# Kernel tuning notes

Hardware: AMD Instinct MI355X
Metric: run time of the kernel (lower is better)

Reference implementation:

```python
"""Hybrid decoder trunk: 4 layers, each with parallel head groups (Hymba-style).

Each layer computes
  h = RMSNorm(x)
  [q|k|v|z|xBC|dt] = h @ W_in                       (one combined input projection)
  attention group : QK-norm + stick-breaking attention (strictly causal, no positional encoding)
  SSD group       : causal depthwise conv + SiLU on x/B/C, Mamba-2 SSD chunked scan, SiLU(z) gate, group RMSNorm
  x = x + concat(attn_out, ssd_out) @ W_out          (one output projection)
  x = x + SwiGLU(RMSNorm(x))

Input  x: (BATCH, SEQ, D_MODEL) float32; per-layer parameters stacked on a leading DEPTH axis.
Output  : (BATCH, SEQ, D_MODEL).
"""
import math
import jax, jax.numpy as jnp
from jax import lax

D_MODEL = 2048
BATCH = 16
SEQ = 2048
DEPTH = 4

D_MIX = D_MODEL
ATT_WIDTH = D_MIX // 2
SSM_WIDTH = D_MIX - ATT_WIDTH
ATT_HEAD_DIM = 128
ATT_HEADS = ATT_WIDTH // ATT_HEAD_DIM
ATT_BLOCK = 128
SSM_HEAD_DIM = 64
SSM_HEADS = SSM_WIDTH // SSM_HEAD_DIM
SSM_GROUPS = 2
SSM_HEADS_PER_GROUP = SSM_HEADS // SSM_GROUPS
SSM_STATE = 128
CONV_WIDTH = 4
CONV_DIM = SSM_WIDTH + 2 * SSM_GROUPS * SSM_STATE
SSD_CHUNK = 128
D_FF = -(-8 * D_MODEL // (3 * 256)) * 256
IN_DIM = 3 * ATT_WIDTH + SSM_WIDTH + CONV_DIM + SSM_HEADS
EPS = 1e-6


def rmsnorm(x, g):
    xf = x.astype(jnp.float32)
    y = xf * lax.rsqrt(jnp.mean(xf * xf, axis=-1, keepdims=True) + EPS)
    return (y * g.astype(jnp.float32)).astype(x.dtype)


def stick_breaking_attention(q, k, v):
    bsz, s, h, dh = q.shape
    nb = s // ATT_BLOCK
    scale = dh ** -0.5
    qf = q.astype(jnp.float32).transpose(0, 2, 1, 3)
    kf = k.astype(jnp.float32).transpose(0, 2, 1, 3)
    vf = v.astype(jnp.float32).transpose(0, 2, 1, 3)
    q_blocks = qf.reshape(bsz, h, nb, ATT_BLOCK, dh).transpose(2, 0, 1, 3, 4)
    key_pos = jnp.arange(s)

    def one_block(args):
        qb, blk = args
        z = jnp.einsum('bhqd,bhkd->bhqk', qb, kf) * scale
        query_pos = blk * ATT_BLOCK + jnp.arange(ATT_BLOCK)
        mask = key_pos[None, :] < query_pos[:, None]
        log_beta = jax.nn.log_sigmoid(z)
        log_remain = jnp.where(mask, log_beta - z, 0.0)
        later = lax.cumsum(log_remain, axis=3, reverse=True) - log_remain
        weights = jnp.where(mask, jnp.exp(log_beta + later), 0.0)
        return jnp.einsum('bhqk,bhkd->bhqd', weights, vf)

    out = lax.map(one_block, (q_blocks, jnp.arange(nb)))
    out = out.transpose(1, 0, 3, 2, 4).reshape(bsz, s, h, dh)
    return out.astype(q.dtype)


def causal_depthwise_conv(u, w, bias):
    s = u.shape[1]
    up = jnp.pad(u, ((0, 0), (CONV_WIDTH - 1, 0), (0, 0)))
    out = bias
    for i in range(CONV_WIDTH):
        out = out + up[:, i:i + s] * w[i]
    return out


def ssd_chunked(x, dt, a, b_in, c_in, d_skip):
    bsz, s, h, p = x.shape
    nc = s // SSD_CHUNK
    g, hg, n = SSM_GROUPS, SSM_HEADS_PER_GROUP, SSM_STATE
    xf = x.astype(jnp.float32)
    dtf = dt.astype(jnp.float32)
    xdt = (xf * dtf[..., None]).reshape(bsz, nc, SSD_CHUNK, g, hg, p)
    bc = b_in.astype(jnp.float32).reshape(bsz, nc, SSD_CHUNK, g, n)
    cc = c_in.astype(jnp.float32).reshape(bsz, nc, SSD_CHUNK, g, n)
    da = (dtf * a.astype(jnp.float32)).reshape(bsz, nc, SSD_CHUNK, g, hg)
    a_cum = jnp.cumsum(da, axis=2)
    pos = jnp.arange(SSD_CHUNK)
    causal = (pos[:, None] >= pos[None, :])[:, :, None, None]
    seg = a_cum[:, :, :, None] - a_cum[:, :, None, :]
    decay = jnp.exp(jnp.where(causal, seg, -jnp.inf))
    cb = jnp.einsum('bclgn,bcsgn->bclsg', cc, bc)
    y_diag = jnp.einsum('bclsg,bclsgi,bcsgip->bclgip', cb, decay, xdt)
    decay_to_end = jnp.exp(a_cum[:, :, -1:] - a_cum)
    states = jnp.einsum('bcsgn,bcsgi,bcsgip->bcgipn', bc, decay_to_end, xdt)
    chunk_decay = jnp.exp(a_cum[:, :, -1])

    def step(h_prev, inp):
        st, dec = inp
        return h_prev * dec[..., None, None] + st, h_prev

    h0 = jnp.zeros((bsz, g, hg, p, n), jnp.float32)
    _, h_in = lax.scan(step, h0, (states.transpose(1, 0, 2, 3, 4, 5), chunk_decay.transpose(1, 0, 2, 3)))
    h_in = h_in.transpose(1, 0, 2, 3, 4, 5)
    y_off = jnp.einsum('bclgn,bcgipn,bclgi->bclgip', cc, h_in, jnp.exp(a_cum))
    y = (y_diag + y_off).reshape(bsz, s, h, p) + xf * d_skip.astype(jnp.float32)[:, None]
    return y


def hybrid_layer(x, norm_mix, w_in, q_gain, k_gain, conv_w, conv_b, dt_bias, a_log, d_skip,
                 attn_out_gain, ssm_out_gain, w_out, norm_ffn, w_gate, w_up, w_down):
    bsz, s, _ = x.shape
    h = rmsnorm(x, norm_mix)
    proj = h @ w_in
    splits = [ATT_WIDTH, 2 * ATT_WIDTH, 3 * ATT_WIDTH, 3 * ATT_WIDTH + SSM_WIDTH,
              3 * ATT_WIDTH + SSM_WIDTH + CONV_DIM]
    q, k, v, z, xbc, dt = jnp.split(proj, splits, axis=-1)

    q = rmsnorm(q.reshape(bsz, s, ATT_HEADS, ATT_HEAD_DIM), q_gain)
    k = rmsnorm(k.reshape(bsz, s, ATT_HEADS, ATT_HEAD_DIM), k_gain)
    v = v.reshape(bsz, s, ATT_HEADS, ATT_HEAD_DIM)
    o_att = stick_breaking_attention(q, k, v).reshape(bsz, s, ATT_WIDTH)
    o_att = rmsnorm(o_att, attn_out_gain)

    xbc = jax.nn.silu(causal_depthwise_conv(xbc, conv_w, conv_b))
    xs, bm, cm = jnp.split(xbc, [SSM_WIDTH, SSM_WIDTH + SSM_GROUPS * SSM_STATE], axis=-1)
    dt = jax.nn.softplus(dt.astype(jnp.float32) + dt_bias.astype(jnp.float32))
    a = -jnp.exp(a_log.astype(jnp.float32))
    y = ssd_chunked(xs.reshape(bsz, s, SSM_HEADS, SSM_HEAD_DIM), dt, a,
                    bm.reshape(bsz, s, SSM_GROUPS, SSM_STATE),
                    cm.reshape(bsz, s, SSM_GROUPS, SSM_STATE), d_skip)
    y = y.reshape(bsz, s, SSM_WIDTH) * jax.nn.silu(z.astype(jnp.float32))
    yg = y.reshape(bsz, s, SSM_GROUPS, SSM_WIDTH // SSM_GROUPS)
    yg = yg * lax.rsqrt(jnp.mean(yg * yg, axis=-1, keepdims=True) + EPS)
    o_ssm = (yg.reshape(bsz, s, SSM_WIDTH) * ssm_out_gain.astype(jnp.float32)).astype(x.dtype)

    x = x + jnp.concatenate([o_att, o_ssm], axis=-1) @ w_out

    h = rmsnorm(x, norm_ffn)
    x = x + (jax.nn.silu(h @ w_gate) * (h @ w_up)) @ w_down
    return x


def setup_inputs(seed: int = 0) -> dict:
    key = jax.random.key(seed)
    ks = jax.random.split(key, 18)
    f32 = jnp.float32

    def normal(k, shape, scale):
        return jax.random.normal(k, shape, f32) * scale

    x = normal(ks[0], (BATCH, SEQ, D_MODEL), 1.0)
    norm_mix = 1.0 + normal(ks[1], (DEPTH, D_MODEL), 0.02)
    w_in = normal(ks[2], (DEPTH, D_MODEL, IN_DIM), D_MODEL ** -0.5)
    q_gain = 1.0 + normal(ks[3], (DEPTH, ATT_HEAD_DIM), 0.02)
    k_gain = 1.0 + normal(ks[4], (DEPTH, ATT_HEAD_DIM), 0.02)
    conv_w = normal(ks[5], (DEPTH, CONV_WIDTH, CONV_DIM), CONV_WIDTH ** -0.5)
    conv_b = normal(ks[6], (DEPTH, CONV_DIM), 0.01)
    dt0 = jnp.exp(jax.random.uniform(ks[7], (DEPTH, SSM_HEADS), f32, math.log(1e-3), math.log(1e-1)))
    dt_bias = dt0 + jnp.log(-jnp.expm1(-dt0))
    a_log = jnp.log(jax.random.uniform(ks[8], (DEPTH, SSM_HEADS), f32, 1.0, 16.0))
    d_skip = 1.0 + normal(ks[9], (DEPTH, SSM_HEADS), 0.02)
    attn_out_gain = 1.0 + normal(ks[10], (DEPTH, ATT_WIDTH), 0.02)
    ssm_out_gain = 1.0 + normal(ks[11], (DEPTH, SSM_WIDTH), 0.02)
    w_out = normal(ks[12], (DEPTH, D_MIX, D_MODEL), D_MIX ** -0.5)
    norm_ffn = 1.0 + normal(ks[13], (DEPTH, D_MODEL), 0.02)
    w_gate = normal(ks[14], (DEPTH, D_MODEL, D_FF), D_MODEL ** -0.5)
    w_up = normal(ks[15], (DEPTH, D_MODEL, D_FF), D_MODEL ** -0.5)
    w_down = normal(ks[16], (DEPTH, D_FF, D_MODEL), D_FF ** -0.5)
    return {'x': x, 'norm_mix': norm_mix, 'w_in': w_in, 'q_gain': q_gain, 'k_gain': k_gain,
            'conv_w': conv_w, 'conv_b': conv_b, 'dt_bias': dt_bias, 'a_log': a_log, 'd_skip': d_skip,
            'attn_out_gain': attn_out_gain, 'ssm_out_gain': ssm_out_gain, 'w_out': w_out,
            'norm_ffn': norm_ffn, 'w_gate': w_gate, 'w_up': w_up, 'w_down': w_down}


def reference(x, norm_mix, w_in, q_gain, k_gain, conv_w, conv_b, dt_bias, a_log, d_skip,
              attn_out_gain, ssm_out_gain, w_out, norm_ffn, w_gate, w_up, w_down):
    for i in range(DEPTH):
        x = hybrid_layer(x, norm_mix[i], w_in[i], q_gain[i], k_gain[i], conv_w[i], conv_b[i],
                         dt_bias[i], a_log[i], d_skip[i], attn_out_gain[i], ssm_out_gain[i],
                         w_out[i], norm_ffn[i], w_gate[i], w_up[i], w_down[i])
    return x
```

## Files before the change

kernel.hip:

```cpp
#include <hip/hip_runtime.h>
#include <cstdio>
#include <cstdint>
namespace pg8 {
#define PG8_LAS __attribute__((address_space(3)))
typedef unsigned short bf16_t;
typedef short bf16x8 __attribute__((ext_vector_type(8)));
typedef float f32x4 __attribute__((ext_vector_type(4)));
typedef unsigned u32x4 __attribute__((ext_vector_type(4)));
constexpr int BM = 256, BK = 64, HALF = 128, HTB = HALF * BK * 2  , STAGE_BYTES = 8 * HTB, NXCD = 8, WGM = 8;

__host__ __device__ __forceinline__ int lds_byte(int r, int c) { const int st = (r >> 4) * 2 + (c >> 5), rr = r & 15, cc = c & 31, ob = rr * 64 + cc * 2; return st * 1024 + (ob ^ (((ob >> 9) & 1) << 5)); }
__host__ __device__ __forceinline__ void stage_rc(int b, int& R, int& C) { const int st = b / 1024, sb = b % 1024, swz = sb ^ (((sb >> 9) & 1) << 5); R = (st >> 1) * 16 + swz / 64; C = (st & 1) * 32 + (swz % 64) / 2; }
__host__ __device__ __forceinline__ int perm32(int rho) { const int n = rho >> 4, i = rho & 15; return 8 * (i >> 2) + 4 * n + (i & 3); }

struct Unit { int pm, pn, seg; };
struct Gemm { const bf16_t* A; const bf16_t* Bt; int M, N, K, lda, ldb; };

struct StaticOrder {
    int nM, nN, nwg, G, c, wgm;
    __host__ __device__ void init(int M, int N, int G_, int c_, int wgm_ = WGM) { nM = M / BM; nN = N / BM; nwg = nM * nN; G = G_; c = c_; wgm = wgm_; }
    __host__ __device__ bool next(int i, Unit& u) const {
        const long L = (long)i * G + c; if (L >= nwg) return false;
        int wgid = (int)L; { const int q = nwg / NXCD, r = nwg % NXCD, xcd = wgid % NXCD, off = wgid / NXCD; wgid = (xcd < r ? xcd * (q + 1) : r * (q + 1) + (xcd - r) * q) + off; }
        const int nig = wgm * nN, gid = wgid / nig, fm = gid * wgm, gsz = (nM - fm) < wgm ? (nM - fm) : wgm;
        u.pm = fm + ((wgid % nig) % gsz); u.pn = (wgid % nig) / gsz; u.seg = 0; return true;
    }
    static constexpr bool KSEG = false;
    __host__ __device__ int kt0(const Unit&) const { return 0; }
    __host__ __device__ int nkt(const Unit&, int ntK) const { return ntK; }
    __host__ __device__ bool fresh(const Unit&) const { return true; }
    __device__ __forceinline__ void a_ready(const Unit&) const {}
    __device__ __forceinline__ void done(const Unit&) const {}
};
struct KSegOrder : StaticOrder {
    static constexpr bool KSEG = true;
    __host__ __device__ bool next(int i, Unit& u) const { if (!StaticOrder::next(i / 3, u)) return false; u.seg = i % 3; return true; }
    __host__ __device__ int kt0(const Unit& u) const { return u.seg == 0 ? 0 : (u.seg == 1 ? 16 : 24); }
    __host__ __device__ int nkt(const Unit& u, int) const { return u.seg == 0 ? 16 : 8; }
    __host__ __device__ bool fresh(const Unit& u) const { return u.seg == 0; }
};

__device__ __forceinline__ unsigned cvt_pk_bf16(float lo, float hi) { unsigned r; asm volatile("v_cvt_pk_bf16_f32 %0, %1, %2" : "=v"(r) : "v"(lo), "v"(hi)); return r; }
constexpr float RMS_EPS = 1e-6f;
__device__ __forceinline__ float row_sumsq32(const float* ssq, int row) { const f32x4* p = (const f32x4*)(ssq + (size_t)row * 32); float s = 0.f;
#pragma unroll
    for (int i = 0; i < 8; ++i) { const f32x4 v = p[i]; s += (v[0] + v[1]) + (v[2] + v[3]); }
    return s; }
__device__ __forceinline__ float row_rstd(const float* ssq, int row, float inv_n) { return 1.0f / sqrtf(row_sumsq32(ssq, row) * inv_n + RMS_EPS); }
__device__ __forceinline__ float silu_f(float v) { return v * __builtin_amdgcn_rcpf(1.0f + __expf(-v)); }

constexpr float QSCALE = 0.08838834764831845f * 1.4426950408889634f;
struct EpiProj {
    static constexpr bool PERM = true, AFTER_DRAIN = false, RESCALE = false;
    bf16_t* O; int ldc; const float* ssq; float inv_n; const PG8_LAS float* gains; PG8_LAS float* xch; const PG8_LAS float* tbl; int gid0; size_t toff;
    __device__ __forceinline__ float rstd_of(const Unit& u, int rloc, int row) const { return tbl[(((u.pm >> 3) - gid0) & 3) * 256 + rloc]; }
    __device__ __forceinline__ void operator()(const f32x4 (&acc)[2][2][4][2], const Unit& u, int wr, int wc, int fr, int fq) const {
        asm volatile("" : "+v"(fr), "+v"(fq));
        const int row0 = u.pm * BM + wr * 64 + fr, col0 = u.pn * BM + wc * 32 + 8 * fq;
        bf16_t* const Ob = O + (size_t)(u.pm >> 4) * toff;
        if (u.pn < 8) {
#pragma unroll
            for (int ai = 0; ai < 2; ++ai)
#pragma unroll
                for (int m = 0; m < 4; ++m) { const int rloc = ai * HALF + wr * 64 + m * 16 + fr;
#pragma unroll
                    for (int bj = 0; bj < 2; ++bj) { const f32x4 a = acc[ai][bj][m][0], b = acc[ai][bj][m][1];
                        float ss = ((a[0] * a[0] + a[1] * a[1]) + (a[2] * a[2] + a[3] * a[3])) + ((b[0] * b[0] + b[1] * b[1]) + (b[2] * b[2] + b[3] * b[3]));
                        ss += __shfl_xor(ss, 16); ss += __shfl_xor(ss, 32);
                        if (fq == 0) xch[(rloc * 2 + bj) * 4 + wc] = ss; } }
            asm volatile("s_waitcnt lgkmcnt(0)" ::: "memory"); __builtin_amdgcn_s_barrier(); asm volatile("" ::: "memory");
            const PG8_LAS float* gp = gains + ((u.pn < 4) ? 0 : 128) + wc * 32 + 8 * fq;
            const f32x4 g0 = *(const PG8_LAS f32x4*)gp, g1 = *(const PG8_LAS f32x4*)(gp + 4);
#pragma unroll
            for (int ai = 0; ai < 2; ++ai)
#pragma unroll
                for (int m = 0; m < 4; ++m) { const int rloc = ai * HALF + wr * 64 + m * 16 + fr, row = row0 + ai * HALF + m * 16; const float rs = rstd_of(u, rloc, row);
                    bf16_t* rowp = Ob + (size_t)row * ldc + col0;
#pragma unroll
                    for (int bj = 0; bj < 2; ++bj) { const f32x4 p = *(const PG8_LAS f32x4*)(xch + (rloc * 2 + bj) * 4); const float tot = (p[0] + p[1]) + (p[2] + p[3]);
                        const float hr = rs / sqrtf(tot * rs * rs * (1.0f / 128.0f) + RMS_EPS);
                        const f32x4 v0 = acc[ai][bj][m][0] * hr * g0, v1 = acc[ai][bj][m][1] * hr * g1;
                        u32x4 w; w.x = cvt_pk_bf16(v0[0], v0[1]); w.y = cvt_pk_bf16(v0[2], v0[3]); w.z = cvt_pk_bf16(v1[0], v1[1]); w.w = cvt_pk_bf16(v1[2], v1[3]);
                        *(u32x4*)(rowp + bj * HALF) = w; } }
        } else if (u.pn >= 12 && u.pn < 16) {
#pragma unroll
        for (int ai = 0; ai < 2; ++ai)
#pragma unroll
            for (int m = 0; m < 4; ++m) { const int row = row0 + ai * HALF + m * 16; const float rs = rstd_of(u, ai * HALF + wr * 64 + m * 16 + fr, row);
                bf16_t* rowp = Ob + (size_t)row * ldc + col0;
#pragma unroll
                for (int bj = 0; bj < 2; ++bj) { f32x4 v0 = acc[ai][bj][m][0] * rs, v1 = acc[ai][bj][m][1] * rs;
#pragma unroll
                    for (int j = 0; j < 4; ++j) { v0[j] = v0[j] * __builtin_amdgcn_rcpf(1.0f + __expf(-v0[j])); v1[j] = v1[j] * __builtin_amdgcn_rcpf(1.0f + __expf(-v1[j])); }
                    u32x4 w; w.x = cvt_pk_bf16(v0[0], v0[1]); w.y = cvt_pk_bf16(v0[2], v0[3]); w.z = cvt_pk_bf16(v1[0], v1[1]); w.w = cvt_pk_bf16(v1[2], v1[3]);
                    *(u32x4*)(rowp + bj * HALF) = w; } }
        } else {
#pragma unroll
        for (int ai = 0; ai < 2; ++ai)
#pragma unroll
            for (int m = 0; m < 4; ++m) { const int row = row0 + ai * HALF + m * 16; const float rs = rstd_of(u, ai * HALF + wr * 64 + m * 16 + fr, row);
                bf16_t* rowp = Ob + (size_t)row * ldc + col0;
#pragma unroll
                for (int bj = 0; bj < 2; ++bj) { const f32x4 v0 = acc[ai][bj][m][0] * rs, v1 = acc[ai][bj][m][1] * rs;
                    u32x4 w; w.x = cvt_pk_bf16(v0[0], v0[1]); w.y = cvt_pk_bf16(v0[2], v0[3]); w.z = cvt_pk_bf16(v1[0], v1[1]); w.w = cvt_pk_bf16(v1[2], v1[3]);
                    *(u32x4*)(rowp + bj * HALF) = w; } }
        }
    }
};
struct EpiSwiGLU {
    static constexpr bool PERM = true, AFTER_DRAIN = false, RESCALE = false;
    bf16_t* O; int ldc; const float* ssq; float inv_n; const PG8_LAS float* tbl; int gid0;
    __device__ __forceinline__ void operator()(const f32x4 (&acc)[2][2][4][2], const Unit& u, int wr, int wc, int fr, int fq) const {
        asm volatile("" : "+v"(fr), "+v"(fq));
        const int row0 = u.pm * BM + wr * 64 + fr, col0 = u.pn * HALF + wc * 32 + 8 * fq;
#pragma unroll
        for (int ai = 0; ai < 2; ++ai)
#pragma unroll
            for (int m = 0; m < 4; ++m) { const int row = row0 + ai * HALF + m * 16; const float rs = tbl[(((u.pm >> 3) - gid0) & 3) * 256 + ai * HALF + wr * 64 + m * 16 + fr];
                const f32x4 g0 = acc[ai][0][m][0] * rs, g1 = acc[ai][0][m][1] * rs, u0 = acc[ai][1][m][0] * rs, u1 = acc[ai][1][m][1] * rs;
                float h[8];
#pragma unroll
                for (int j = 0; j < 4; ++j) { h[j] = silu_f(g0[j]) * u0[j]; h[4 + j] = silu_f(g1[j]) * u1[j]; }
                u32x4 w; w.x = cvt_pk_bf16(h[0], h[1]); w.y = cvt_pk_bf16(h[2], h[3]); w.z = cvt_pk_bf16(h[4], h[5]); w.w = cvt_pk_bf16(h[6], h[7]);
                *(u32x4*)(O + (size_t)row * ldc + col0) = w; }
    }
};
template <bool RS> struct EpiResid {
    static constexpr bool PERM = true, AFTER_DRAIN = false, RESCALE = false;
    const bf16_t* xbi; bf16_t* xb; float* outf; float* ssq_out; int ldc; int final_f32; const PG8_LAS float* ftab;
    __device__ __forceinline__ void mid(f32x4 (&acc)[2][2][4][2], const Unit& u, int wr, int fr) const {
        asm volatile("" : "+v"(fr));
        const PG8_LAS float* f = ftab + ((u.pm >> 2) & 3) * 768 + u.seg * 256 + wr * 64 + fr;
#pragma unroll
        for (int ai = 0; ai < 2; ++ai)
#pragma unroll
            for (int m = 0; m < 4; ++m) { const float sc = f[ai * HALF + m * 16];
#pragma unroll
                for (int bj = 0; bj < 2; ++bj)
#pragma unroll
                    for (int n = 0; n < 2; ++n) acc[ai][bj][m][n] = acc[ai][bj][m][n] * sc; }
    }
    __device__ __forceinline__ void operator()(const f32x4 (&acc)[2][2][4][2], const Unit& u, int wr, int wc, int fr, int fq) const {
        asm volatile("" : "+v"(fr), "+v"(fq));
        const int row0 = u.pm * BM + wr * 64 + fr, col0 = u.pn * BM + wc * 32 + 8 * fq;
#pragma unroll
        for (int ai = 0; ai < 2; ++ai) {
            u32x4 xv[4][2];
#pragma unroll
            for (int m = 0; m < 4; ++m)
#pragma unroll
                for (int bj = 0; bj < 2; ++bj) xv[m][bj] = *(const u32x4*)(xbi + (size_t)(row0 + ai * HALF + m * 16) * ldc + col0 + bj * HALF);
#pragma unroll
            for (int m = 0; m < 4; ++m) { const int row = row0 + ai * HALF + m * 16; float s = 0.f;
                const float s3 = RS ? ftab[((u.pm >> 2) & 3) * 768 + 512 + ai * HALF + wr * 64 + m * 16 + fr] : 1.0f;
#pragma unroll
                for (int bj = 0; bj < 2; ++bj) { const size_t off = (size_t)row * ldc + col0 + bj * HALF; const u32x4 xw = xv[m][bj];
                    f32x4 a0, a1;
                    a0[0] = __builtin_bit_cast(float, xw.x << 16); a0[1] = __builtin_bit_cast(float, xw.x & 0xffff0000u); a0[2] = __builtin_bit_cast(float, xw.y << 16); a0[3] = __builtin_bit_cast(float, xw.y & 0xffff0000u);
                    a1[0] = __builtin_bit_cast(float, xw.z << 16); a1[1] = __builtin_bit_cast(float, xw.z & 0xffff0000u); a1[2] = __builtin_bit_cast(float, xw.w << 16); a1[3] = __builtin_bit_cast(float, xw.w & 0xffff0000u);
                    a0 = a0 + acc[ai][bj][m][0] * s3; a1 = a1 + acc[ai][bj][m][1] * s3;
                    s += (a0[0] * a0[0] + a0[1] * a0[1]) + (a0[2] * a0[2] + a0[3] * a0[3]) + (a1[0] * a1[0] + a1[1] * a1[1]) + (a1[2] * a1[2] + a1[3] * a1[3]);
                    if (final_f32) { *(f32x4*)(outf + off) = a0; *(f32x4*)(outf + off + 4) = a1; }
                    else { u32x4 w; w.x = cvt_pk_bf16(a0[0], a0[1]); w.y = cvt_pk_bf16(a0[2], a0[3]); w.z = cvt_pk_bf16(a1[0], a1[1]); w.w = cvt_pk_bf16(a1[2], a1[3]); *(u32x4*)(xb + off) = w; } }
                s += __shfl_xor(s, 16); s += __shfl_xor(s, 32);
                if (fq == 0) ssq_out[(size_t)row * 32 + u.pn * 4 + wc] = s; }
        }
    }
};

template <class Epi, class Sched, bool ALIGN_EPI = false, bool SP2 = false>
__device__ __forceinline__ void gemm_phase(PG8_LAS unsigned char* lds, const Gemm g, const Sched& S, const Epi& E, const int wave_id) {
    int tid_ = threadIdx.x; asm volatile("" : "+v"(tid_));
    const int tid = tid_, wid = __builtin_amdgcn_readfirstlane(tid >> 6), lane = tid & 63, wr = wid >> 2, wc = wid & 3, fr = lane & 15, fq = lane >> 4;
    const int K = g.K, ntK = K / BK;
    unsigned voffA[2], voffB[2];
#pragma unroll
    for (int i = 0; i < 2; ++i) { int R, C; stage_rc(tid * 16 + i * 8192, R, C); const int Rb = Epi::PERM ? ((R & ~31) + perm32(R & 31)) : R;
        voffA[i] = (unsigned)(R * g.lda + C) * 2u; voffB[i] = (unsigned)(Rb * g.ldb + C) * 2u; }
    const size_t kstep = (size_t)(BK * 2);
    const size_t hstepA = (size_t)HALF * g.lda * 2, hstepB = (size_t)HALF * g.ldb * 2;
    const size_t tstepA = 2 * hstepA, tstepB = 2 * hstepB;
    const unsigned ldsw = (unsigned)wid * 1024u;
    const int aoff = lds_byte(wr * 64 + fr, fq * 8), boff = lds_byte(wc * 32 + fr, fq * 8);
#define PG8_SA(b, h) (((b) * 2 + (h)) * HTB)
#define PG8_SB(b, h) ((4 + (b) * 2 + (h)) * HTB)
#define PG8_STAGE(bufoff, gbase, voff) do { _Pragma("unroll") for (int _i = 0; _i < 2; ++_i) \
        __builtin_amdgcn_global_load_lds((const unsigned*)((const char*)(gbase) + (voff)[_i]), (PG8_LAS unsigned*)(lds + (bufoff) + ldsw + _i * 8192), 16, 0, 0); } while (0)
#define PG8_LDA(dst, b, h) do { _Pragma("unroll") for (int m = 0; m < 4; ++m) _Pragma("unroll") for (int k = 0; k < 2; ++k) dst[m][k] = *(const PG8_LAS bf16x8*)(lds + PG8_SA(b, h) + aoff + m * 2048 + k * 1024); } while (0)
#define PG8_LDB(dst, b, h) do { _Pragma("unroll") for (int n = 0; n < 2; ++n) _Pragma("unroll") for (int k = 0; k < 2; ++k) dst[n][k] = *(const PG8_LAS bf16x8*)(lds + PG8_SB(b, h) + boff + n * 2048 + k * 1024); } while (0)
#define PG8_MMA(ai, bj, At, Bt) do { __builtin_amdgcn_s_setprio(1); _Pragma("unroll") for (int m = 0; m < 4; ++m) _Pragma("unroll") for (int n = 0; n < 2; ++n) _Pragma("unroll") for (int k = 0; k < 2; ++k) \
        acc[ai][bj][m][n] = __builtin_amdgcn_mfma_f32_16x16x32_bf16(Bt[n][k], At[m][k], acc[ai][bj][m][n], 0, 0, 0); __builtin_amdgcn_s_setprio(0); } while (0)
#define PG8_WAIT_V(n) asm volatile("s_waitcnt vmcnt(" #n ")" ::: "memory")
#define PG8_WAIT_L(n) asm volatile("s_waitcnt lgkmcnt(" #n ")" ::: "memory")
#define PG8_BAR __builtin_amdgcn_s_barrier()
#define PG8_SCHED __builtin_amdgcn_sched_barrier(0)
    Unit cur, nxt; int ui = 0;
    if (!S.next(0, cur)) return;
    f32x4 acc[2][2][4][2];
#pragma unroll
    for (int a = 0; a < 2; ++a)
#pragma unroll
        for (int b = 0; b < 2; ++b)
#pragma unroll
            for (int m = 0; m < 4; ++m)
#pragma unroll
                for (int n = 0; n < 2; ++n) acc[a][b][m][n] = (f32x4){0.f, 0.f, 0.f, 0.f};
    bf16x8 At[4][2], B0[2][2], B1[2][2];
    const char* cA = (const char*)g.A + (size_t)cur.pm * tstepA + (size_t)S.kt0(cur) * kstep; const char* cB = (const char*)g.Bt + (size_t)cur.pn * tstepB + (size_t)S.kt0(cur) * kstep;
    S.a_ready(cur);
    if constexpr (SP2) {
        PG8_STAGE(PG8_SB(0, 0), cB, voffB); PG8_STAGE(PG8_SB(0, 1), cB + hstepB, voffB); PG8_STAGE(PG8_SA(0, 0), cA, voffA); PG8_STAGE(PG8_SA(0, 1), cA + hstepA, voffA);
        if (wr == 1) PG8_BAR;
        PG8_WAIT_V(2); PG8_BAR;
        PG8_STAGE(PG8_SB(1, 0), cB + kstep, voffB); PG8_STAGE(PG8_SA(1, 0), cA + kstep, voffA); PG8_STAGE(PG8_SB(1, 1), cB + hstepB + kstep, voffB);
        PG8_WAIT_V(6); PG8_BAR;
    } else {
        PG8_STAGE(PG8_SB(0, 0), cB, voffB); PG8_STAGE(PG8_SA(0, 0), cA, voffA); PG8_STAGE(PG8_SB(0, 1), cB + hstepB, voffB); PG8_STAGE(PG8_SA(0, 1), cA + hstepA, voffA);
        if (wr == 1) PG8_BAR;
        PG8_WAIT_V(4); PG8_BAR;
        PG8_STAGE(PG8_SB(1, 0), cB + kstep, voffB); PG8_STAGE(PG8_SA(1, 0), cA + kstep, voffA); PG8_STAGE(PG8_SB(1, 1), cB + hstepB + kstep, voffB);
        PG8_WAIT_V(6); PG8_BAR;
    }
    for (;;) {
        const bool has_next = S.next(ui + 1, nxt);
        const char* nA = has_next ? (const char*)g.A + (size_t)nxt.pm * tstepA + (size_t)S.kt0(nxt) * kstep : cA; const char* nB = has_next ? (const char*)g.Bt + (size_t)nxt.pn * tstepB + (size_t)S.kt0(nxt) * kstep : cB;
        const int nt = S.nkt(cur, ntK);
        for (int t = 0; t < nt; t += 2) {
            const bool last = (t == nt - 2);
            const char* a1 = cA + (size_t)(t + 1) * kstep;
            const char* a2 = last ? nA : cA + (size_t)(t + 2) * kstep; const char* b2 = last ? nB : cB + (size_t)(t + 2) * kstep;
            const char* a3 = a2 + kstep; const char* b3 = b2 + kstep;
            if (last && has_next) S.a_ready(nxt);
            if constexpr (SP2) {
            PG8_LDB(B0, 0, 0); PG8_LDB(B1, 0, 1); PG8_SCHED; PG8_LDA(At, 0, 0); PG8_STAGE(PG8_SA(1, 1), a1 + hstepA, voffA);
            PG8_WAIT_V(8); PG8_WAIT_L(0); PG8_BAR; PG8_MMA(0, 0, At, B0); PG8_MMA(0, 1, At, B1); PG8_BAR; PG8_SCHED;
            PG8_LDA(At, 0, 1); PG8_STAGE(PG8_SB(0, 0), b2, voffB); PG8_STAGE(PG8_SB(0, 1), b2 + hstepB, voffB); PG8_STAGE(PG8_SA(0, 0), a2, voffA);
            PG8_WAIT_V(8); PG8_WAIT_L(0); PG8_BAR; PG8_MMA(1, 0, At, B0); PG8_MMA(1, 1, At, B1); PG8_BAR; PG8_SCHED;
            PG8_LDB(B0, 1, 0); PG8_LDB(B1, 1, 1); PG8_SCHED; PG8_LDA(At, 1, 0); PG8_STAGE(PG8_SA(0, 1), a2 + hstepA, voffA);
            PG8_WAIT_V(8); PG8_WAIT_L(0); PG8_BAR; PG8_MMA(0, 0, At, B0); PG8_MMA(0, 1, At, B1); PG8_BAR; PG8_SCHED;
            PG8_LDA(At, 1, 1); PG8_STAGE(PG8_SB(1, 0), b3, voffB); PG8_STAGE(PG8_SB(1, 1), b3 + hstepB, voffB); PG8_STAGE(PG8_SA(1, 0), a3, voffA);
            PG8_WAIT_V(8); PG8_WAIT_L(0); PG8_BAR; PG8_MMA(1, 0, At, B0); PG8_MMA(1, 1, At, B1); PG8_BAR; PG8_SCHED;
            } else {
            PG8_LDB(B0, 0, 0); PG8_SCHED; PG8_LDA(At, 0, 0); PG8_STAGE(PG8_SA(1, 1), a1 + hstepA, voffA);
            PG8_WAIT_L(8); PG8_BAR; PG8_WAIT_L(0); PG8_MMA(0, 0, At, B0); PG8_BAR; PG8_SCHED;
            PG8_LDB(B1, 0, 1); PG8_STAGE(PG8_SB(0, 0), b2, voffB);
            PG8_BAR; PG8_WAIT_L(0); PG8_MMA(0, 1, At, B1); PG8_BAR;
            PG8_LDA(At, 0, 1); PG8_STAGE(PG8_SA(0, 0), a2, voffA);
            PG8_BAR; PG8_WAIT_L(0); PG8_MMA(1, 0, At, B0); PG8_BAR; PG8_SCHED;
            PG8_STAGE(PG8_SB(0, 1), b2 + hstepB, voffB);
            PG8_WAIT_V(6); PG8_BAR; PG8_MMA(1, 1, At, B1); PG8_BAR;
            PG8_LDB(B0, 1, 0); PG8_SCHED; PG8_LDA(At, 1, 0); PG8_STAGE(PG8_SA(0, 1), a2 + hstepA, voffA);
            PG8_WAIT_L(8); PG8_BAR; PG8_WAIT_L(0); PG8_MMA(0, 0, At, B0); PG8_BAR; PG8_SCHED;
            PG8_LDB(B1, 1, 1); PG8_STAGE(PG8_SB(1, 0), b3, voffB);
            PG8_BAR; PG8_WAIT_L(0); PG8_MMA(0, 1, At, B1); PG8_BAR;
            PG8_LDA(At, 1, 1); PG8_STAGE(PG8_SA(1, 0), a3, voffA);
            PG8_BAR; PG8_WAIT_L(0); PG8_MMA(1, 0, At, B0); PG8_BAR; PG8_SCHED;
            PG8_STAGE(PG8_SB(1, 1), b3 + hstepB, voffB);
            PG8_WAIT_V(6); PG8_BAR; PG8_MMA(1, 1, At, B1); PG8_BAR;
            }
        }
        if constexpr (ALIGN_EPI) { if (wr == 0) PG8_BAR; }
        if constexpr (!Epi::AFTER_DRAIN) { if constexpr (Sched::KSEG) { if (cur.seg < 2) E.mid(acc, cur, wr, fr); else E(acc, cur, wr, wc, fr, fq); } else E(acc, cur, wr, wc, fr, fq); S.done(cur); }
        if (!has_next) break;
        if (S.fresh(nxt))
#pragma unroll
        for (int a = 0; a < 2; ++a)
#pragma unroll
            for (int b = 0; b < 2; ++b)
#pragma unroll
                for (int m = 0; m < 4; ++m)
#pragma unroll
                    for (int n = 0; n < 2; ++n) acc[a][b][m][n] = (f32x4){0.f, 0.f, 0.f, 0.f};
        cur = nxt; cA = nA; cB = nB; ++ui;
        if constexpr (ALIGN_EPI) { if (wr == 1) PG8_BAR; }
    }
    PG8_WAIT_V(0);
    if constexpr (!ALIGN_EPI) { if (wr == 0) PG8_BAR; }
    PG8_BAR;
    if constexpr (Epi::AFTER_DRAIN) { E.fused(acc, cur, wr, wc, fr, fq, lds, wid, lane); S.done(cur); }
#undef PG8_SA
#undef PG8_SB
#undef PG8_STAGE
#undef PG8_LDA
#undef PG8_LDB
#undef PG8_MMA
#undef PG8_WAIT_V
#undef PG8_WAIT_L
#undef PG8_BAR
#undef PG8_SCHED
}
}

#ifndef MK_ONE_LAUNCH
#define MK_ONE_LAUNCH 1
#endif
constexpr int NWAVES = 8, NT = NWAVES * 64;

constexpr int BATCH = 16, SEQ = 2048, DM = 2048, DEPTH = 4;
constexpr int M = BATCH * SEQ;
constexpr int HD = 128, NH = 8, SHD = 64, SNH = 16, NST = 128, DFF = 5632;
constexpr int DFF_LD = 5696;
constexpr int IN_DIM = 5648, NPROJ = 5632;
constexpr int COL_K = 1024, COL_V = 2048, COL_Z = 3072, COL_XBC = 4096, CONV_DIM = 1536;
constexpr int N_PHASES = 7;

constexpr size_t MiB = 1u << 20;
constexpr size_t WS_CTL = 0;
constexpr size_t ZERO_BYTES = 1 * MiB;
constexpr size_t WS_DT = 4 * MiB;
constexpr size_t WS_WDT = 6 * MiB;
constexpr size_t WS_WIN = 8 * MiB;
constexpr size_t WS_WOUT = 96 * MiB;
constexpr size_t WS_WGU = 128 * MiB;
constexpr size_t WS_WDN = 304 * MiB;
constexpr size_t WS_XB0 = 394 * MiB;
constexpr size_t WS_XB1 = 522 * MiB;
constexpr size_t WS_PROJ = 650 * MiB;
constexpr size_t WS_SSQ = 1006 * MiB;
constexpr size_t SSQ_X0 = 0, SSQ_X1 = (size_t)M * 32 * 4, SSQ_ATT = (size_t)M * 64 * 4, SSQ_SSM = (size_t)M * 72 * 4;
constexpr size_t WS_END = 1020 * MiB;
static_assert(WS_SSQ + (size_t)M * 104 * 4 <= WS_END && WS_DT + (size_t)M * 16 * 4 <= WS_WDT && WS_WDT + (size_t)DEPTH * 16 * DM * 2 <= WS_WIN, "ws map a");
static_assert(WS_WIN + (size_t)DEPTH * NPROJ * DM * 2 <= WS_WOUT && WS_WOUT + (size_t)DEPTH * DM * DM * 2 <= WS_WGU && WS_WGU + (size_t)DEPTH * 2 * DFF * DM * 2 <= WS_WDN, "ws map b");
static_assert(WS_WDN + (size_t)DEPTH * DM * DFF_LD * 2 <= WS_XB0 && WS_XB0 + (size_t)M * DM * 2 <= WS_XB1 && WS_XB1 + (size_t)M * DM * 2 <= WS_PROJ && WS_PROJ + (size_t)M * DFF_LD * 2 <= WS_SSQ, "ws map c");
constexpr int CW_BAR = 4096;
constexpr size_t PROJ_TOFF = (size_t)4096 * (DFF_LD - NPROJ);
static_assert(DFF_LD >= NPROJ, "proj team slices");

constexpr int RING_BYTES = 131072;
constexpr int XCH_OFF = RING_BYTES + 1024;
constexpr int FTAB_OFF = RING_BYTES + 1024;
constexpr int TBL_OFF = RING_BYTES + 9216;
constexpr int GAIN_OFF = TBL_OFF + 4096;
constexpr int MISC_OFF = 147456 - 128;
constexpr int LDS_BYTES = 147456;

#define GAS __attribute__((address_space(1)))
#define LAS __attribute__((address_space(3)))
typedef unsigned short bf16;
typedef unsigned v4u __attribute__((ext_vector_type(4)));
typedef unsigned v2u __attribute__((ext_vector_type(2)));
typedef float f32x4 __attribute__((ext_vector_type(4)));
typedef short bf16x8 __attribute__((ext_vector_type(8)));
typedef GAS unsigned gu32;
#define RLX_AGENT __ATOMIC_RELAXED, __HIP_MEMORY_SCOPE_AGENT
#define LDS_WAIT() asm volatile("s_waitcnt lgkmcnt(0)" ::: "memory")
#define VM_WAIT() asm volatile("s_waitcnt vmcnt(0)" ::: "memory")
__device__ __forceinline__ unsigned f2bf(float f) { unsigned u = __builtin_bit_cast(unsigned, f); return (u + 0x7fffu + ((u >> 16) & 1u)) >> 16; }
__device__ __forceinline__ unsigned pk2(float lo, float hi) { return f2bf(lo) | (f2bf(hi) << 16); }
__device__ __forceinline__ float bflo(unsigned w) { return __builtin_bit_cast(float, w << 16); }
__device__ __forceinline__ float bfhi(unsigned w) { return __builtin_bit_cast(float, w & 0xffff0000u); }
__device__ __forceinline__ float bf1(bf16 h) { return __builtin_bit_cast(float, (unsigned)h << 16); }
__device__ __forceinline__ float wave_sum(float v) {
#pragma unroll
    for (int o = 1; o < 64; o <<= 1) v += __shfl_xor(v, o);
    return v;
}
constexpr float EPS = 1e-6f;
#define XB_TMO      128
#define XB_XCNT(j)  (256  + 64 * (j))
#define XB_XSUB(j)  (1280 + 64 * (j))
#define XB_XGEN(j)  (2304 + 64 * (j))
#define XB_TOP      3328
#define XB_TOPGEN   3392
#define XB_TSUB(j)  (3456 + 64 * (j))
#define XB_TGEN(j)  (3968 + 64 * (j))
#define XB_TMAX(j)  (4480 + 64 * (j))
#define XB_TMIN(j)  (4992 + 64 * (j))
#define XCD_BAR_WORDS 5504
#define XB_SPIN_CAP (1u << 18)

__device__ __forceinline__ unsigned xb_ld(unsigned* p)              { return __hip_atomic_load(p, __ATOMIC_RELAXED, __HIP_MEMORY_SCOPE_AGENT); }
__device__ __forceinline__ unsigned xb_add(unsigned* p, unsigned v) { return __hip_atomic_fetch_add(p, v, __ATOMIC_RELAXED, __HIP_MEMORY_SCOPE_AGENT); }
__device__ __forceinline__ unsigned xb_xcc_id() { return (unsigned)__builtin_amdgcn_s_getreg((3 << 11) | 20) & 0xFu; }
#define XB_SPIN(cond, bar) do { unsigned _sp = 0; while (cond) { __builtin_amdgcn_s_sleep(1); \
    if ((++_sp & 255u) == 0u) { if (xb_ld(&(bar)[XB_TMO])) break; if (_sp > XB_SPIN_CAP) { atomicAdd(&(bar)[XB_TMO], 1u); break; } } } } while (0)

struct XcdBarrier {
    unsigned* bar; unsigned x;
    volatile LAS unsigned* st;
};

__device__ __forceinline__ XcdBarrier xcd_barrier_post(unsigned* bar, volatile LAS unsigned* st) {
    XcdBarrier b; b.bar = bar; b.x = xb_xcc_id(); b.st = st;
    if (threadIdx.x == 0) (void)xb_add(&bar[XB_XCNT(b.x)], 1u);
    return b;
}
__device__ __forceinline__ void xcd_barrier_complete(unsigned* bar, unsigned x, unsigned& nloc, unsigned& nx) {
    const unsigned G = gridDim.x * gridDim.y * gridDim.z;
    unsigned sum, cnt, mine, sp = 0u;
    for (;;) {
        sum = 0u; cnt = 0u; mine = 0u;
#pragma unroll
        for (unsigned j = 0; j < 16; ++j) { const unsigned c = xb_ld(&bar[XB_XCNT(j)]); sum += c; cnt += (c > 0u) ? 1u : 0u; mine = (j == x) ? c : mine; }
        if (sum == G) break;
        __builtin_amdgcn_s_sleep(1);
        if ((++sp & 255u) == 0u) { if (xb_ld(&bar[XB_TMO])) break; if (sp > XB_SPIN_CAP) { atomicAdd(&bar[XB_TMO], 1u); break; } }
    }
    nloc = mine > 0u ? mine : 1u; nx = cnt > 0u ? cnt : 1u;
}

__device__ __forceinline__ void xcd_barrier(const XcdBarrier& b) {
    asm volatile("s_waitcnt vmcnt(0)" ::: "memory");
    __syncthreads();
    if (threadIdx.x == 0) {
        unsigned* bar = b.bar;
        __builtin_amdgcn_s_waitcnt(0);
        unsigned nloc = b.st[0], nx = b.st[1];
        if (nloc == 0u) { xcd_barrier_complete(bar, b.x, nloc, nx); b.st[0] = nloc; b.st[1] = nx; }
        const unsigned old = xb_add(&bar[XB_XSUB(b.x)], 1u);
        const unsigned gen = old / nloc;
        if (old + 1u == (gen + 1u) * nloc) {
            __builtin_amdgcn_fence(__ATOMIC_RELEASE, "agent");
            asm volatile("s_waitcnt vmcnt(0)" ::: "memory");
            const unsigned og = xb_add(&bar[XB_TOP], 1u);
            const unsigned tg = og / nx;
            if (og + 1u == (tg + 1u) * nx) xb_add(&bar[XB_TOPGEN], 1u);
            else XB_SPIN(xb_ld(&bar[XB_TOPGEN]) == tg, bar);
            __builtin_amdgcn_fence(__ATOMIC_ACQUIRE, "agent");
            xb_add(&bar[XB_XGEN(b.x)], 1u);
            asm volatile("s_waitcnt vmcnt(0)" ::: "memory");
        } else {
            XB_SPIN(xb_ld(&bar[XB_XGEN(b.x)]) == gen, bar);
            __builtin_amdgcn_fence(__ATOMIC_ACQUIRE, "agent");
            asm volatile("s_waitcnt vmcnt(0)" ::: "memory");
        }
    }
    __syncthreads();
}

__device__ __forceinline__ void transpose_item(const float* W, int ldw, int k0, int n0, const float* gain, bf16* WT, int ldt, int drow0, LAS float* scr, int lane) {
    float wv_[64];
#pragma unroll
    for (int i = 0; i < 64; ++i) wv_[i] = W[(size_t)(k0 + i) * ldw + n0 + lane];
#pragma unroll
    for (int i = 0; i < 64; ++i) { const float gn = gain ? gain[k0 + i] : 1.0f; scr[i * 65 + lane] = wv_[i] * gn; }
    LDS_WAIT(); asm volatile("" ::: "memory");
    const int c = lane & 7;
#pragma unroll
    for (int j = 0; j < 8; ++j) { const int n = (lane >> 3) + 8 * j; const LAS float* s = scr + (8 * c) * 65 + n;
        v4u o; o.x = pk2(s[0 * 65], s[1 * 65]); o.y = pk2(s[2 * 65], s[3 * 65]); o.z = pk2(s[4 * 65], s[5 * 65]); o.w = pk2(s[6 * 65], s[7 * 65]);
        *(GAS v4u*)(WT + (size_t)(drow0 + n) * ldt + k0 + 8 * c) = o; }
    LDS_WAIT(); asm volatile("" ::: "memory");
}

struct Ptrs {
    const float *x, *norm_mix, *w_in, *q_gain, *k_gain, *conv_w, *conv_b, *dt_bias, *a_log, *d_skip, *attn_gain, *ssm_gain, *w_out, *norm_ffn, *w_gate, *w_up, *w_down;
    float* out; unsigned char* ws;
};

__device__ __forceinline__ void prologue(const Ptrs& P, LAS unsigned char* lds, int vcu, int G, int wave, int lane) {
    LAS float* scr = (LAS float*)(lds + wave * 16640);
    const int gw = vcu * NWAVES + wave, NGW = G * NWAVES;
    bf16* WIN = (bf16*)(P.ws + WS_WIN); bf16* WOUT = (bf16*)(P.ws + WS_WOUT); bf16* WGU = (bf16*)(P.ws + WS_WGU); bf16* WDN = (bf16*)(P.ws + WS_WDN);
    constexpr int I_IN = 32 * 88, I_OUT = 32 * 32, I_G = 32 * 88, I_DN = 88 * 32, I_LAYER = I_IN + I_OUT + 2 * I_G + I_DN;
    for (int it = gw; it < DEPTH * I_LAYER; it += NGW) {
        const int l = it / I_LAYER; int r = it % I_LAYER;
        if (r < I_IN) { const int kb = r / 88, nb = r % 88;
            transpose_item(P.w_in + (size_t)l * DM * IN_DIM, IN_DIM, 64 * kb, 64 * nb, P.norm_mix + l * DM, WIN + (size_t)l * NPROJ * DM, DM, 64 * nb, scr, lane); continue; }
        r -= I_IN;
        if (r < I_OUT) { const int kb = r / 32, nb = r % 32; const int k0 = 64 * kb;
            const float* gain = (k0 < 1024) ? (P.attn_gain + l * 1024) : (P.ssm_gain + l * 1024 - 1024);
            transpose_item(P.w_out + (size_t)l * DM * DM, DM, k0, 64 * nb, gain, WOUT + (size_t)l * DM * DM, DM, 64 * nb, scr, lane); continue; }
        r -= I_OUT;
        if (r < 2 * I_G) { const int up = r / I_G; r -= up * I_G; const int kb = r / 88, nb = r % 88; const int n0 = 64 * nb;
            const float* W = (up ? P.w_up : P.w_gate) + (size_t)l * DM * DFF;
            transpose_item(W, DFF, 64 * kb, n0, P.norm_ffn + l * DM, WGU + (size_t)l * 2 * DFF * DM, DM, 256 * (n0 / 128) + (n0 % 128) + 128 * up, scr, lane); continue; }
        r -= 2 * I_G;
        { const int kb = r / 32, nb = r % 32;
            transpose_item(P.w_down + (size_t)l * DFF * DM, DM, 64 * kb, 64 * nb, nullptr, WDN + (size_t)l * DM * DFF_LD, DFF_LD, 64 * nb, scr, lane); }
    }
    { bf16* WDT = (bf16*)(P.ws + WS_WDT);
      for (int idx = gw * 64 + lane; idx < DEPTH * 16 * DM; idx += NGW * 64) { const int l = idx / (16 * DM), j = (idx / DM) % 16, k = idx % DM;
          WDT[idx] = (bf16)f2bf(P.w_in[(size_t)l * DM * IN_DIM + (size_t)k * IN_DIM + NPROJ + j] * P.norm_mix[l * DM + k]); } }
    { bf16* XB0 = (bf16*)P.out; float* ssq = (float*)(P.ws + WS_SSQ + SSQ_X0);
      for (int row = gw; row < M; row += NGW) {
          const GAS f32x4* xr = (const GAS f32x4*)(P.x + (size_t)row * DM) + lane; GAS v2u* o8 = (GAS v2u*)(XB0 + (size_t)row * DM) + lane;
          float s = 0.f;
#pragma unroll
          for (int j = 0; j < 8; ++j) { const f32x4 v = xr[64 * j]; s += (v.x * v.x + v.y * v.y) + (v.z * v.z + v.w * v.w); v2u w; w.x = pk2(v.x, v.y); w.y = pk2(v.z, v.w); o8[64 * j] = w; }
          s = wave_sum(s);
          if (lane < 32) ssq[(size_t)row * 32 + lane] = (lane == 0) ? s : 0.f; } }
}

__device__ __forceinline__ void dt_pass(const bf16* xb, const bf16* wdt, const float* ssq, float* dtbuf, int vcu, int G, int wave, int lane, LAS unsigned char* lds) {
    constexpr int WPITCH = 2 * DM + 16;
    { const int tid = wave * 64 + lane;
      __syncthreads();
#pragma unroll
      for (int i = 0; i < (16 * DM * 2 / 16) / NT; ++i) { const int n = tid + NT * i, r = n >> 8, c = n & 255;
          *(LAS v4u*)(lds + r * WPITCH + 16 * c) = *(const v4u*)(wdt + (size_t)r * DM + 8 * c); }
      __syncthreads(); }
    const int gw = vcu * NWAVES + wave, NGW = G * NWAVES;
    for (int g = gw; g < M / 16; g += NGW) {
        const int row0 = 16 * g;
        const bf16* ap = xb + (size_t)(row0 + (lane & 15)) * DM + 8 * (lane >> 4);
        const LAS unsigned char* bp = lds + (lane & 15) * WPITCH + 16 * (lane >> 4);
        f32x4 acc = (f32x4){0.f, 0.f, 0.f, 0.f};
#pragma unroll 8
        for (int s = 0; s < DM / 32; ++s) { const bf16x8 a = *(const bf16x8*)(ap + 32 * s), b = *(const LAS bf16x8*)(bp + 64 * s);
            acc = __builtin_amdgcn_mfma_f32_16x16x32_bf16(a, b, acc, 0, 0, 0); }
#pragma unroll
        for (int i = 0; i < 4; ++i) { const int row = row0 + 4 * (lane >> 4) + i; const float rs = pg8::row_rstd(ssq, row, 1.0f / DM);
            dtbuf[(size_t)row * 16 + (lane & 15)] = acc[i] * rs; }
    }
}

namespace att {
typedef bf16x8 bf16x8_t;
typedef float f32x16 __attribute__((ext_vector_type(16)));
typedef short s16x4 __attribute__((ext_vector_type(4)));
constexpr float ATT_STOP = 1e-24f;
constexpr int KBUF0 = 0, VBUF0 = 32768, TILE_BYTES = 16384, FLAGS = 65536;
__device__ __forceinline__ unsigned off_b(unsigned row, unsigned ch) { return 256u * row + 16u * (ch ^ (((row & 3) << 2) | ((row >> 2) & 3))); }
__device__ __forceinline__ unsigned cvtpk(float lo, float hi) { unsigned r; asm volatile("v_cvt_pk_bf16_f32 %0, %1, %2" : "=v"(r) : "v"(lo), "v"(hi)); return r; }

template <bool DIAG> __device__ __forceinline__ void stick_block(const f32x16& sa, float& P, float (&W)[16], int kq, int hh) {
    float rr[16];
#pragma unroll
    for (int r = 0; r < 16; ++r) { const float u = __builtin_amdgcn_exp2f(sa[r]); float r1 = __builtin_amdgcn_rcpf(1.0f + u);
        if (DIAG) { const bool valid = (kq + (r & 3) + 8 * (r >> 2) + 4 * hh) < 0; r1 = valid ? r1 : 1.0f; }
        rr[r] = r1; }
    float Gq[4], Gp[4];
#pragma unroll
    for (int g = 0; g < 4; ++g) { Gq[g] = (rr[4 * g] * rr[4 * g + 1]) * (rr[4 * g + 2] * rr[4 * g + 3]); Gp[g] = __shfl_xor(Gq[g], 32); }
    float T = P;
#pragma unroll
    for (int g = 3; g >= 0; --g) { const float base = T * (hh ? 1.0f : Gp[g]);
        const float e3 = base, e2 = e3 * rr[4 * g + 3], e1 = e2 * rr[4 * g + 2], e0 = e1 * rr[4 * g + 1];
        W[4 * g + 3] = e3 - rr[4 * g + 3] * e3; W[4 * g + 2] = e2 - rr[4 * g + 2] * e2; W[4 * g + 1] = e1 - rr[4 * g + 1] * e1; W[4 * g] = e0 - rr[4 * g] * e0;
        T = T * (Gq[g] * Gp[g]); }
    P = T;
}

#define ATT_LOAD_HEAD(b_, h_, qb_) do { int tz_ = tid; asm volatile("" : "+v"(tz_)); const int ln_ = tz_ & 63, wv_ = __builtin_amdgcn_readfirstlane(tz_ >> 6); \
        const size_t rb_ = (size_t)(b_) * SEQ; const int t0_ = 256 * (qb_); const bf16* pj_ = proj + (size_t)((b_) >> 1) * PROJ_TOFF; \
        const bf16* qp_ = pj_ + (rb_ + t0_ + 32 * wv_ + (ln_ & 31)) * NPROJ + (h_) * HD + 8 * (ln_ >> 5); \
        _Pragma("unroll") for (int ks_ = 0; ks_ < 8; ++ks_) qf[ks_] = *(const bf16x8*)(qp_ + 16 * ks_); \
        const bf16* kp_ = pj_ + (rb_ + (tz_ >> 4) + 64 * (t0_ / 64 + 3)) * NPROJ + COL_K + (h_) * HD + 8 * (tz_ & 15); \
        kr0 = *(const v4u*)kp_; kr1 = *(const v4u*)(kp_ + (size_t)32 * NPROJ); vr0 = *(const v4u*)(kp_ + (COL_V - COL_K)); vr1 = *(const v4u*)(kp_ + (size_t)32 * NPROJ + (COL_V - COL_K)); } while (0)
__device__ __forceinline__ void attn_unit(const bf16* proj, bf16* mix, float* ssq_att, int b, int h, int qb, LAS unsigned char* lds, int tid,
                                          bf16x8 (&qf)[8], v4u& kr0, v4u& kr1, v4u& vr0, v4u& vr1, int nb, int nh, int nqb) {
    const int lane = tid & 63, wave = __builtin_amdgcn_readfirstlane(tid >> 6), qi = lane & 31, hh = lane >> 5;
    const int t0 = 256 * qb, q0 = t0 + 32 * wave;
    const size_t rowbase = (size_t)b * SEQ;
    f32x16 oT[4];
#pragma unroll
    for (int c = 0; c < 4; ++c)
#pragma unroll
        for (int r = 0; r < 16; ++r) oT[c][r] = 0.f;
    float P = 1.0f; bool wdone = false;
    const unsigned kbase = off_b(qi, hh);
    unsigned vbase[2];
    { const unsigned blk = (lane >> 4) & 1, q4 = (lane & 15) >> 2, p = lane & 3;
#pragma unroll
      for (int t = 0; t < 2; ++t) vbase[t] = off_b(8 * t + 4 * hh + q4, 2 * blk + (p >> 1)) + 8 * (p & 1); }
    const int srow = tid >> 4, sch = tid & 15;
    const bf16* kg0 = proj + (size_t)(b >> 1) * PROJ_TOFF + (rowbase + srow) * NPROJ + COL_K + h * HD + 8 * sch;
    const unsigned soff0 = off_b(srow, sch), soff1 = off_b(srow + 32, sch);
    const int nt = t0 / 64 + 4;
    __syncthreads();
    *(LAS v4u*)(lds + KBUF0 + soff0) = kr0; *(LAS v4u*)(lds + KBUF0 + soff1) = kr1; *(LAS v4u*)(lds + VBUF0 + soff0) = vr0; *(LAS v4u*)(lds + VBUF0 + soff1) = vr1;
    __syncthreads();
    for (int it = 0; it < nt; ++it) {
        const int kt = nt - 1 - it, s0 = 64 * kt, buf = it & 1;
        if (it + 1 < nt) { const bf16* kp = kg0 + (size_t)(s0 - 64) * NPROJ;
            kr0 = *(const v4u*)kp; kr1 = *(const v4u*)(kp + (size_t)32 * NPROJ); vr0 = *(const v4u*)(kp + (COL_V - COL_K)); vr1 = *(const v4u*)(kp + (size_t)32 * NPROJ + (COL_V - COL_K)); }
        const LAS unsigned char* kimg = lds + KBUF0 + buf * TILE_BYTES; const LAS unsigned char* vimg = lds + VBUF0 + buf * TILE_BYTES;
#pragma unroll
        for (int blk = 1; blk >= 0; --blk) {
            const int kb0 = s0 + 32 * blk;
            if (kb0 <= q0 + 30 && !wdone) {
                f32x16 sa;
#pragma unroll
                for (int r = 0; r < 16; ++r) sa[r] = 0.f;
#pragma unroll
                for (int ks = 0; ks < 8; ++ks) { const bf16x8 kf = *(const LAS bf16x8*)(kimg + ((kbase ^ (unsigned)(ks << 5)) + 8192u * blk));
                    sa = __builtin_amdgcn_mfma_f32_32x32x16_bf16(kf, qf[ks], sa, 0, 0, 0); }
                s16x4 vlo[4], vhi[4], wlo[4], whi[4];
#pragma unroll
                for (int c = 0; c < 4; ++c) {
                    vlo[c] = __builtin_amdgcn_ds_read_tr16_b64_v4i16((LAS s16x4*)(vimg + ((vbase[0] ^ (unsigned)(c << 6)) + 8192u * blk)));
                    vhi[c] = __builtin_amdgcn_ds_read_tr16_b64_v4i16((LAS s16x4*)(vimg + ((vbase[1] ^ (unsigned)(c << 6)) + 8192u * blk))); }
                __builtin_amdgcn_sched_barrier(0);
                float W[16];
                if (kb0 + 31 >= q0) stick_block<true>(sa, P, W, kb0 - (q0 + qi), hh);
                else stick_block<false>(sa, P, W, 0, hh);
#pragma unroll
                for (int c = 0; c < 4; ++c) {
                    wlo[c] = __builtin_amdgcn_ds_read_tr16_b64_v4i16((LAS s16x4*)(vimg + ((vbase[0] ^ (unsigned)(c << 6)) + 4096u + 8192u * blk)));
                    whi[c] = __builtin_amdgcn_ds_read_tr16_b64_v4i16((LAS s16x4*)(vimg + ((vbase[1] ^ (unsigned)(c << 6)) + 4096u + 8192u * blk))); }
                __builtin_amdgcn_sched_barrier(0);
                { v4u wp; wp.x = cvtpk(W[0], W[1]); wp.y = cvtpk(W[2], W[3]); wp.z = cvtpk(W[4], W[5]); wp.w = cvtpk(W[6], W[7]);
                  const bf16x8 wf = __builtin_bit_cast(bf16x8, wp);
#pragma unroll
                  for (int c = 0; c < 4; ++c) oT[c] = __builtin_amdgcn_mfma_f32_32x32x16_bf16(__builtin_shufflevector(vlo[c], vhi[c], 0, 1, 2, 3, 4, 5, 6, 7), wf, oT[c], 0, 0, 0); }
                { v4u wp; wp.x = cvtpk(W[8], W[9]); wp.y = cvtpk(W[10], W[11]); wp.z = cvtpk(W[12], W[13]); wp.w = cvtpk(W[14], W[15]);
                  const bf16x8 wf = __builtin_bit_cast(bf16x8, wp);
#pragma unroll
                  for (int c = 0; c < 4; ++c) oT[c] = __builtin_amdgcn_mfma_f32_32x32x16_bf16(__builtin_shufflevector(wlo[c], whi[c], 0, 1, 2, 3, 4, 5, 6, 7), wf, oT[c], 0, 0, 0); }
            }
        }
        { wdone = __all(P < ATT_STOP); if (lane == 0) ((LAS unsigned*)(lds + FLAGS))[(it & 1) * 8 + wave] = wdone ? 1u : 0u; }
        if (it + 1 < nt) { const unsigned nb = (buf ^ 1) * TILE_BYTES;
            *(LAS v4u*)(lds + KBUF0 + nb + soff0) = kr0; *(LAS v4u*)(lds + KBUF0 + nb + soff1) = kr1; *(LAS v4u*)(lds + VBUF0 + nb + soff0) = vr0; *(LAS v4u*)(lds + VBUF0 + nb + soff1) = vr1; }
        __syncthreads();
        { const LAS v4u* fl = (const LAS v4u*)(lds + FLAGS + (it & 1) * 32); const v4u a = fl[0], c2 = fl[1];
          if ((a.x & a.y & a.z & a.w & c2.x & c2.y & c2.z & c2.w) != 0u) break; }
    }
    ATT_LOAD_HEAD(nb, nh, nqb);
    { float ss = 0.f;
#pragma unroll
      for (int c = 0; c < 4; ++c)
#pragma unroll
          for (int r = 0; r < 16; ++r) ss += oT[c][r] * oT[c][r];
      ss += __shfl_xor(ss, 32);
      const size_t row = rowbase + q0 + qi;
      if (hh == 0) ssq_att[row * 8 + h] = ss;
      bf16* op = mix + row * DM + h * HD + 8 * hh;
#pragma unroll
      for (int c = 0; c < 4; ++c)
#pragma unroll
          for (int g = 0; g < 4; g += 2) {
              const auto rx = __builtin_amdgcn_permlane32_swap(cvtpk(oT[c][4 * g], oT[c][4 * g + 1]), cvtpk(oT[c][4 * g + 4], oT[c][4 * g + 5]), false, false);
              const auto ry = __builtin_amdgcn_permlane32_swap(cvtpk(oT[c][4 * g + 2], oT[c][4 * g + 3]), cvtpk(oT[c][4 * g + 6], oT[c][4 * g + 7]), false, false);
              v4u w; w.x = rx[0]; w.y = ry[0]; w.z = rx[1]; w.w = ry[1]; *(v4u*)(op + 32 * c + 8 * g) = w; } }
}
}

namespace ssd {
using att::f32x16; using att::s16x4; using att::off_b; using att::cvtpk;
constexpr int IMG = 16384, C_IMG = 0, B_IMG = 2 * IMG, X_IMG = 4 * IMG, H_IMG = 6 * IMG;
constexpr int SC_OFF = RING_BYTES + 1024;
constexpr int NCH = SEQ / 64, CSW = CONV_DIM;
__device__ __forceinline__ float wave_incl_scan(float v) {
#define SSD_DPP_ADD(ctrl, rmask) do { const float t_ = __builtin_bit_cast(float, __builtin_amdgcn_update_dpp(0, __builtin_bit_cast(int, v), (ctrl), (rmask), 0xf, true)); v += t_; } while (0)
    SSD_DPP_ADD(0x111, 0xf); SSD_DPP_ADD(0x112, 0xf); SSD_DPP_ADD(0x114, 0xf); SSD_DPP_ADD(0x118, 0xf);
    SSD_DPP_ADD(0x142, 0xa);
    SSD_DPP_ADD(0x143, 0xc);
#undef SSD_DPP_ADD
    return v;
}
__device__ __forceinline__ float softplus_f(float v) { const float e = __expf(v); return v > 20.f ? v : (e < 0.015625f ? e * (1.0f - e * (0.5f - e * (0.33333334f - 0.25f * e))) : __logf(1.0f + e)); }
#define SSD_BAR() do { asm volatile("s_waitcnt lgkmcnt(0)" ::: "memory"); __builtin_amdgcn_s_barrier(); asm volatile("" ::: "memory"); } while (0)

__device__ __forceinline__ void conv_prepass(const bf16* proj, bf16* cs, const float* conv_w, const float* conv_b, int vcu, int G, int tid, LAS unsigned char* lds) {
    constexpr int NIT_ALL = (M / 8) * (CSW / 8), NIT_TEAM = NIT_ALL / 8;
    const bool teams = (G == 256);
    const int gt = teams ? (vcu >> 5) * NIT_TEAM + (vcu & 31) * NT + tid : vcu * NT + tid, NGT = teams ? 32 * NT : G * NT, NIT = teams ? ((vcu >> 5) + 1) * NIT_TEAM : NIT_ALL;
    LAS float* wl = (LAS float*)lds;
    __syncthreads();
    for (int i = tid; i < 5 * CONV_DIM / 4; i += NT) ((LAS f32x4*)wl)[i] = (i < CONV_DIM) ? ((const f32x4*)conv_w)[i] : ((const f32x4*)conv_b)[i - CONV_DIM];
    __syncthreads();
    v4u nraw[11];
#define CP_LOAD(it_) do { const int ch_ = (it_) % (CSW / 8), rb_ = (it_) / (CSW / 8); const int row0_ = 8 * rb_, t0_ = row0_ % SEQ; const bf16* src_ = proj + (size_t)row0_ * NPROJ + (size_t)(row0_ >> 12) * PROJ_TOFF + COL_XBC + 8 * ch_; \
        _Pragma("unroll") for (int i_ = 0; i_ < 11; ++i_) { if (t0_ - 3 + i_ >= 0) nraw[i_] = *(const v4u*)(src_ + (ptrdiff_t)(i_ - 3) * NPROJ); else { nraw[i_].x = 0u; nraw[i_].y = 0u; nraw[i_].z = 0u; nraw[i_].w = 0u; } } } while (0)
    if (gt < NIT) CP_LOAD(gt);
    for (int it = gt; it < NIT; it += NGT) {
        const int ch = it % (CSW / 8), rb = it / (CSW / 8); const int row0 = 8 * rb;
        v4u raw[11];
#pragma unroll
        for (int i = 0; i < 11; ++i) raw[i] = nraw[i];
        float cw[4][8], cb[8];
        { const f32x4 b0 = *(const LAS f32x4*)(wl + 4 * CONV_DIM + 8 * ch), b1 = *(const LAS f32x4*)(wl + 4 * CONV_DIM + 8 * ch + 4);
#pragma unroll
          for (int j = 0; j < 4; ++j) { cb[j] = b0[j]; cb[4 + j] = b1[j]; }
#pragma unroll
          for (int k = 0; k < 4; ++k) { const f32x4 w0 = *(const LAS f32x4*)(wl + k * CONV_DIM + 8 * ch), w1 = *(const LAS f32x4*)(wl + k * CONV_DIM + 8 * ch + 4);
#pragma unroll
              for (int j = 0; j < 4; ++j) { cw[k][j] = w0[j]; cw[k][4 + j] = w1[j]; } } }
        if (it + NGT < NIT) CP_LOAD(it + NGT);
#pragma unroll
        for (int i = 0; i < 8; ++i) { float o[8];
#pragma unroll
            for (int j = 0; j < 8; ++j) o[j] = cb[j];
#pragma unroll
            for (int k = 0; k < 4; ++k) { const v4u u = raw[i + k];
                o[0] += cw[k][0] * bflo(u.x); o[1] += cw[k][1] * bfhi(u.x); o[2] += cw[k][2] * bflo(u.y); o[3] += cw[k][3] * bfhi(u.y);
                o[4] += cw[k][4] * bflo(u.z); o[5] += cw[k][5] * bfhi(u.z); o[6] += cw[k][6] * bflo(u.w); o[7] += cw[k][7] * bfhi(u.w); }
#pragma unroll
            for (int j = 0; j < 8; ++j) o[j] = o[j] * __builtin_amdgcn_rcpf(1.0f + __expf(-o[j]));
            v4u w; w.x = cvtpk(o[0], o[1]); w.y = cvtpk(o[2], o[3]); w.z = cvtpk(o[4], o[5]); w.w = cvtpk(o[6], o[7]);
            *(v4u*)(cs + (size_t)(row0 + i) * CSW + 8 * ch) = w; }
    }
#undef CP_LOAD
}

__device__ __forceinline__ void ssd_unit(const bf16* proj, const bf16* cs, const float* dtbuf, bf16* mix, float* ssq_ssm  , float dtb, float a, float Dh,
                                         int b, int head, LAS unsigned char* lds, int tid) {
    const int lane = tid & 63, wave = __builtin_amdgcn_readfirstlane(tid >> 6), g = head >> 3;
    const size_t rowbase = (size_t)b * SEQ;
    LAS float* dtv = (LAS float*)(lds + SC_OFF); LAS float* acm = dtv + 128; LAS float* wvv = dtv + 256;
    __syncthreads();
    { v4u z4; z4.x = 0u; z4.y = 0u; z4.z = 0u; z4.w = 0u; *(LAS v4u*)(lds + H_IMG + tid * 32) = z4; *(LAS v4u*)(lds + H_IMG + tid * 32 + 16) = z4; }
    if (wave >= 6) {
        v4u rgA[20], rgB[20]; float dtA = 0.f, dtB = 0.f;
#define SSD_LOAD(rg, dtraw, cn) do { int lz_ = lane; asm volatile("" : "+v"(lz_)); const int cn_ = (cn) < NCH ? (cn) : NCH - 1; const bf16* base_ = cs + (rowbase + 64 * cn_) * CSW; \
        if (wave == 6) { _Pragma("unroll") for (int k_ = 0; k_ < 16; ++k_) rg[k_] = *(const v4u*)(base_ + (size_t)((lz_ >> 4) + 4 * k_) * CSW + 1280 + 128 * g + 8 * (lz_ & 15)); \
                         _Pragma("unroll") for (int k_ = 0; k_ < 4; ++k_) rg[16 + k_] = *(const v4u*)(base_ + (size_t)((lz_ >> 3) + 8 * k_) * CSW + 64 * head + 8 * (lz_ & 7)); } \
        else { _Pragma("unroll") for (int k_ = 0; k_ < 16; ++k_) rg[k_] = *(const v4u*)(base_ + (size_t)((lz_ >> 4) + 4 * k_) * CSW + 1024 + 128 * g + 8 * (lz_ & 15)); \
               _Pragma("unroll") for (int k_ = 4; k_ < 8; ++k_) rg[12 + k_] = *(const v4u*)(base_ + (size_t)((lz_ >> 3) + 8 * k_) * CSW + 64 * head + 8 * (lz_ & 7)); } \
        dtraw = dtbuf[(rowbase + 64 * cn_ + lz_) * 16 + head]; } while (0)        \

#define SSD_PUT(rg, dtraw, buf) do { int lz_ = lane; asm volatile("" : "+v"(lz_)); \
        if (wave == 6) { _Pragma("unroll") for (int k_ = 0; k_ < 16; ++k_) *(LAS v4u*)(lds + C_IMG + (buf) * IMG + off_b((lz_ >> 4) + 4 * k_, lz_ & 15)) = rg[k_]; \
                         _Pragma("unroll") for (int k_ = 0; k_ < 4; ++k_) *(LAS v4u*)(lds + X_IMG + (buf) * IMG + off_b((lz_ >> 3) + 8 * k_, lz_ & 7)) = rg[16 + k_]; } \
        else { _Pragma("unroll") for (int k_ = 0; k_ < 16; ++k_) *(LAS v4u*)(lds + B_IMG + (buf) * IMG + off_b((lz_ >> 4) + 4 * k_, lz_ & 15)) = rg[k_]; \
               _Pragma("unroll") for (int k_ = 4; k_ < 8; ++k_) *(LAS v4u*)(lds + X_IMG + (buf) * IMG + off_b((lz_ >> 3) + 8 * k_, lz_ & 7)) = rg[12 + k_]; \
               const float dt_ = softplus_f(dtraw + dtb); float ac_ = dt_ * a; \
               ac_ = wave_incl_scan(ac_); \
               const float tot_ = __builtin_bit_cast(float, __builtin_amdgcn_readlane(__builtin_bit_cast(int, ac_), 63)); dtv[(buf) * 64 + lane] = ac_ * 1.44269504f - __log2f(dt_); acm[(buf) * 64 + lane] = ac_; wvv[(buf) * 64 + lane] = dt_ * __expf(tot_ - ac_); } } while (0)
        SSD_LOAD(rgA, dtA, 0); SSD_LOAD(rgB, dtB, 1); SSD_PUT(rgA, dtA, 0); SSD_LOAD(rgA, dtA, 2);
        SSD_BAR();
        for (int c = 0; c < NCH; c += 2) {
            SSD_PUT(rgB, dtB, (c + 1) & 1); SSD_LOAD(rgB, dtB, c + 3);
            SSD_BAR();
            SSD_PUT(rgA, dtA, (c + 2) & 1); SSD_LOAD(rgA, dtA, c + 4);
            SSD_BAR();
        }
#undef SSD_LOAD
#undef SSD_PUT
    } else if (wave < 4) {
        const int lb = wave & 1, pb = wave >> 1;
        v2u zn[4];
        { int lz0 = lane; asm volatile("" : "+v"(lz0));
          const bf16* zp = proj + (rowbase + 32 * lb + (lz0 & 31)) * NPROJ + COL_Z + 64 * head + 32 * pb + 4 * (lz0 >> 5);
#pragma unroll
          for (int g4 = 0; g4 < 4; ++g4) zn[g4] = *(const v2u*)(zp + 8 * g4); }
        SSD_BAR();
        for (int c = 0; c < NCH; ++c) {
            int lz = lane; asm volatile("" : "+v"(lz));
            const int qi = lz & 31, hh = lz >> 5, l = 32 * lb + qi;
            const unsigned kbase = off_b(qi, hh);
            unsigned vbase[2], nbase[2];
            { const unsigned blk = (lz >> 4) & 1, q4 = (lz & 15) >> 2, p = lz & 3;
#pragma unroll
              for (int t = 0; t < 2; ++t) { vbase[t] = off_b(8 * t + 4 * hh + q4, 2 * blk + (p >> 1)) + 8 * (p & 1); nbase[t] = off_b(8 * hh + 4 * t + q4, 2 * blk + (p >> 1)) + 8 * (p & 1); } }
            const int cur = c & 1; const size_t row = rowbase + 64 * c + l;
            const LAS unsigned char* Cim = lds + C_IMG + cur * IMG; const LAS unsigned char* Bim = lds + B_IMG + cur * IMG; const LAS unsigned char* Xim = lds + X_IMG + cur * IMG; const LAS unsigned char* Him = lds + H_IMG + cur * IMG;
            v2u zr[4];
#pragma unroll
            for (int g4 = 0; g4 < 4; ++g4) zr[g4] = zn[g4];
            if (c + 1 < NCH) {
#pragma unroll
                for (int g4 = 0; g4 < 4; ++g4) zn[g4] = *(const v2u*)(proj + (row + 64) * NPROJ + COL_Z + 64 * head + 32 * pb + 8 * g4 + 4 * hh); }
            bf16x8 cf[8];
#pragma unroll
            for (int ks = 0; ks < 8; ++ks) cf[ks] = *(const LAS bf16x8*)(Cim + ((kbase ^ (unsigned)(ks << 5)) + 8192u * lb));
            f32x16 y, y2;
#pragma unroll
            for (int r = 0; r < 16; ++r) { y[r] = 0.f; y2[r] = 0.f; }
#pragma unroll
            for (int ks = 0; ks < 4; ++ks) {
                const s16x4 h0 = __builtin_amdgcn_ds_read_tr16_b64_v4i16((LAS s16x4*)(Him + ((nbase[0] ^ (unsigned)(pb << 6)) + 4096u * ks)));
                const s16x4 h1 = __builtin_amdgcn_ds_read_tr16_b64_v4i16((LAS s16x4*)(Him + ((nbase[1] ^ (unsigned)(pb << 6)) + 4096u * ks)));
                const s16x4 h2 = __builtin_amdgcn_ds_read_tr16_b64_v4i16((LAS s16x4*)(Him + ((nbase[0] ^ (unsigned)((2 + pb) << 6)) + 4096u * ks)));
                const s16x4 h3 = __builtin_amdgcn_ds_read_tr16_b64_v4i16((LAS s16x4*)(Him + ((nbase[1] ^ (unsigned)((2 + pb) << 6)) + 4096u * ks)));
                y = __builtin_amdgcn_mfma_f32_32x32x16_bf16(__builtin_shufflevector(h0, h1, 0, 1, 2, 3, 4, 5, 6, 7), cf[ks], y, 0, 0, 0);
                y2 = __builtin_amdgcn_mfma_f32_32x32x16_bf16(__builtin_shufflevector(h2, h3, 0, 1, 2, 3, 4, 5, 6, 7), cf[4 + ks], y2, 0, 0, 0); }
            const float al = acm[cur * 64 + l]; const float el = __expf(al), al2 = al * 1.44269504f;
#pragma unroll
            for (int r = 0; r < 16; ++r) y[r] = (y[r] + y2[r]) * el;
#pragma unroll
            for (int sb = 0; sb < 2; ++sb) {
                if (sb <= lb) {
                    f32x16 ga, gb;
#pragma unroll
                    for (int r = 0; r < 16; ++r) { ga[r] = 0.f; gb[r] = 0.f; }
#pragma unroll
                    for (int ks = 0; ks < 8; ks += 2) { const bf16x8 b0 = *(const LAS bf16x8*)(Bim + ((kbase ^ (unsigned)(ks << 5)) + 8192u * sb)), b1 = *(const LAS bf16x8*)(Bim + ((kbase ^ (unsigned)((ks + 1) << 5)) + 8192u * sb));
                        ga = __builtin_amdgcn_mfma_f32_32x32x16_bf16(b0, cf[ks], ga, 0, 0, 0); gb = __builtin_amdgcn_mfma_f32_32x32x16_bf16(b1, cf[ks + 1], gb, 0, 0, 0); }
#pragma unroll
                    for (int r = 0; r < 16; ++r) ga[r] += gb[r];
                    float W[16];
#pragma unroll
                    for (int g4 = 0; g4 < 4; ++g4) { const int sq = 32 * sb + 8 * g4 + 4 * hh; const f32x4 as4 = *(const LAS f32x4*)(dtv + cur * 64 + sq);
#pragma unroll
                        for (int i = 0; i < 4; ++i) { float m = ga[4 * g4 + i] * __builtin_amdgcn_exp2f(al2 - as4[i]); if (sb == lb) m = (sq + i <= l) ? m : 0.f; W[4 * g4 + i] = m; } }
#pragma unroll
                    for (int s2 = 0; s2 < 2; ++s2) {
                        v4u wp; wp.x = cvtpk(W[8 * s2], W[8 * s2 + 1]); wp.y = cvtpk(W[8 * s2 + 2], W[8 * s2 + 3]); wp.z = cvtpk(W[8 * s2 + 4], W[8 * s2 + 5]); wp.w = cvtpk(W[8 * s2 + 6], W[8 * s2 + 7]);
                        const bf16x8 wf = __builtin_bit_cast(bf16x8, wp);
                        const s16x4 lo = __builtin_amdgcn_ds_read_tr16_b64_v4i16((LAS s16x4*)(Xim + ((vbase[0] ^ (unsigned)(pb << 6)) + 4096u * s2 + 8192u * sb)));
                        const s16x4 hi = __builtin_amdgcn_ds_read_tr16_b64_v4i16((LAS s16x4*)(Xim + ((vbase[1] ^ (unsigned)(pb << 6)) + 4096u * s2 + 8192u * sb)));
                        const bf16x8 xf = __builtin_shufflevector(lo, hi, 0, 1, 2, 3, 4, 5, 6, 7);
                        y = __builtin_amdgcn_mfma_f32_32x32x16_bf16(xf, wf, y, 0, 0, 0); }
                }
            }
            { float ss = 0.f; bf16* op = mix + row * DM + 1024 + 64 * head + 32 * pb + 8 * hh; v2u wq[4];
#pragma unroll
              for (int g4 = 0; g4 < 4; ++g4) { const v2u xw = *(const LAS v2u*)(Xim + off_b(l, 4 * pb + g4) + 8 * hh);
                  const float xv[4] = {bflo(xw.x), bfhi(xw.x), bflo(xw.y), bfhi(xw.y)}, zv[4] = {bflo(zr[g4].x), bfhi(zr[g4].x), bflo(zr[g4].y), bfhi(zr[g4].y)};
                  float o[4];
#pragma unroll
                  for (int i = 0; i < 4; ++i) { o[i] = (y[4 * g4 + i] + Dh * xv[i]) * zv[i]; ss += o[i] * o[i]; }
                  wq[g4].x = cvtpk(o[0], o[1]); wq[g4].y = cvtpk(o[2], o[3]); }
#pragma unroll
              for (int g4 = 0; g4 < 4; g4 += 2) {
                  const auto rx = __builtin_amdgcn_permlane32_swap(wq[g4].x, wq[g4 + 1].x, false, false); const auto ry = __builtin_amdgcn_permlane32_swap(wq[g4].y, wq[g4 + 1].y, false, false);
                  v4u w; w.x = rx[0]; w.y = ry[0]; w.z = rx[1]; w.w = ry[1]; *(v4u*)(op + 8 * g4) = w; }
              ss += __shfl_xor(ss, 32);
              if (hh == 0) ssq_ssm[row * 32 + head * 2 + pb] = ss; }
            SSD_BAR();
        }
    } else {
        const int pbh = wave - 4;
        f32x16 hacc[4];
#pragma unroll
        for (int j = 0; j < 4; ++j)
#pragma unroll
            for (int r = 0; r < 16; ++r) hacc[j][r] = 0.f;
        SSD_BAR();
        for (int c = 0; c < NCH; ++c) {
            int lz = lane; asm volatile("" : "+v"(lz));
            const int qi = lz & 31, hh = lz >> 5;
            unsigned nbase[2];
            { const unsigned blk = (lz >> 4) & 1, q4 = (lz & 15) >> 2, p = lz & 3;
#pragma unroll
              for (int t = 0; t < 2; ++t) nbase[t] = off_b(8 * hh + 4 * t + q4, 2 * blk + (p >> 1)) + 8 * (p & 1); }
            const int cur = c & 1, nxt = cur ^ 1;
            const LAS unsigned char* Bim = lds + B_IMG + cur * IMG; const LAS unsigned char* Xim = lds + X_IMG + cur * IMG; LAS unsigned char* Hn = lds + H_IMG + nxt * IMG;
            const float eA = __expf(acm[cur * 64 + 63]);
#pragma unroll
            for (int j = 0; j < 4; ++j)
#pragma unroll
                for (int r = 0; r < 16; ++r) hacc[j][r] *= eA;
#pragma unroll
            for (int k4 = 0; k4 < 4; ++k4) {
                const s16x4 xl = __builtin_amdgcn_ds_read_tr16_b64_v4i16((LAS s16x4*)(Xim + ((nbase[0] ^ (unsigned)(pbh << 6)) + 4096u * k4)));
                const s16x4 xh = __builtin_amdgcn_ds_read_tr16_b64_v4i16((LAS s16x4*)(Xim + ((nbase[1] ^ (unsigned)(pbh << 6)) + 4096u * k4)));
                const f32x4 w0 = *(const LAS f32x4*)(wvv + cur * 64 + 16 * k4 + 8 * hh), w1 = *(const LAS f32x4*)(wvv + cur * 64 + 16 * k4 + 8 * hh + 4);
                v4u xp; xp.x = cvtpk(bf1((bf16)xl[0]) * w0[0], bf1((bf16)xl[1]) * w0[1]); xp.y = cvtpk(bf1((bf16)xl[2]) * w0[2], bf1((bf16)xl[3]) * w0[3]);
                        xp.z = cvtpk(bf1((bf16)xh[0]) * w1[0], bf1((bf16)xh[1]) * w1[1]); xp.w = cvtpk(bf1((bf16)xh[2]) * w1[2], bf1((bf16)xh[3]) * w1[3]);
                const bf16x8 xa = __builtin_bit_cast(bf16x8, xp);
#pragma unroll
                for (int j = 0; j < 4; ++j) {
                    const s16x4 bl = __builtin_amdgcn_ds_read_tr16_b64_v4i16((LAS s16x4*)(Bim + ((nbase[0] ^ (unsigned)(j << 6)) + 4096u * k4)));
                    const s16x4 bh = __builtin_amdgcn_ds_read_tr16_b64_v4i16((LAS s16x4*)(Bim + ((nbase[1] ^ (unsigned)(j << 6)) + 4096u * k4)));
                    const bf16x8 bb = __builtin_shufflevector(bl, bh, 0, 1, 2, 3, 4, 5, 6, 7);
                    hacc[j] = __builtin_amdgcn_mfma_f32_32x32x16_bf16(xa, bb, hacc[j], 0, 0, 0); } }
            if (c + 1 < NCH) {
                const unsigned x16 = 16u * ((((unsigned)qi & 3u) << 2) | (((unsigned)qi >> 2) & 3u));
#pragma unroll
                for (int j = 0; j < 4; ++j)
#pragma unroll
                    for (int g4 = 0; g4 < 4; ++g4) { v2u w; w.x = cvtpk(hacc[j][4 * g4], hacc[j][4 * g4 + 1]); w.y = cvtpk(hacc[j][4 * g4 + 2], hacc[j][4 * g4 + 3]);
                        *(LAS v2u*)(Hn + 256u * (32 * (j & 1) + qi) + ((16u * (unsigned)(8 * (j >> 1) + 4 * pbh + g4)) ^ x16) + 8u * hh) = w; } }
            SSD_BAR();
        }
    }
}
#undef SSD_BAR
}

struct Args { const float* in[17]; float* out; unsigned char* ws; int l_lo, l_hi, ph_lo, ph_hi, do_pro, use_bar, pad0, pad1; };
typedef const Args __attribute__((address_space(4))) CArgs;
__device__ __forceinline__ CArgs* kargs() { CArgs* p = (CArgs*)__builtin_amdgcn_kernarg_segment_ptr(); asm volatile("" : "+s"(p)); return p; }
__device__ __forceinline__ int tid_of(int wave_id) { int t = threadIdx.x; asm volatile("" : "+v"(t)); return t; }
__device__ __forceinline__ int vcu_of(int bx, int G) { return (G % 8 == 0) ? (bx % 8) * (G / 8) + bx / 8 : bx; }
__device__ __forceinline__ void grid_bar(LAS unsigned char* lds) {
    CArgs* A = kargs(); if (!A->use_bar) return;
    XcdBarrier b; b.bar = (unsigned*)(A->ws + WS_CTL) + CW_BAR; b.x = xb_xcc_id(); b.st = (volatile LAS unsigned*)(lds + MISC_OFF) + 8;
    xcd_barrier(b);
}
__device__ __forceinline__ void team_setup(LAS unsigned char* lds) {
    CArgs* A = kargs(); if (!A->use_bar) return;
    volatile LAS unsigned* st = (volatile LAS unsigned*)(lds + MISC_OFF) + 8;
    if (threadIdx.x == 0) { unsigned* bar = (unsigned*)(A->ws + WS_CTL) + CW_BAR; bool fast = (gridDim.x == 256u) && A->do_pro;
#pragma unroll
        for (unsigned t = 0; t < 8; ++t) { const unsigned mx = xb_ld(&bar[XB_TMAX(t)]), mn = xb_ld(&bar[XB_TMIN(t)]); fast = fast && mx != 0u && (mx + mn == 17u); }
        st[2] = fast ? 1u : 2u; }
    __syncthreads();
}
__device__ __forceinline__ void team_bar(LAS unsigned char* lds) {
    CArgs* A = kargs(); if (!A->use_bar) return;
    volatile LAS unsigned* st = (volatile LAS unsigned*)(lds + MISC_OFF) + 8;
    if (st[2] != 1u) { grid_bar(lds); return; }
    asm volatile("s_waitcnt vmcnt(0)" ::: "memory");
    __syncthreads();
    if (threadIdx.x == 0) {
        unsigned* bar = (unsigned*)(A->ws + WS_CTL) + CW_BAR; const unsigned team = blockIdx.x & 7u, nteam = gridDim.x >> 3;
        __builtin_amdgcn_s_waitcnt(0);
        const unsigned old = xb_add(&bar[XB_TSUB(team)], 1u);
        const unsigned gen = old / nteam;
        if (old + 1u == (gen + 1u) * nteam) xb_add(&bar[XB_TGEN(team)], 1u);
        else XB_SPIN(xb_ld(&bar[XB_TGEN(team)]) == gen, bar);
        __builtin_amdgcn_fence(__ATOMIC_ACQUIRE, "agent");
        asm volatile("s_waitcnt vmcnt(0)" ::: "memory");
    }
    __syncthreads();
}
__device__ __forceinline__ int build_rstd_tbl(const float* ssq, LAS float* tbl, int N_, int tid) {
    pg8::StaticOrder S; S.init(M, N_, (int)gridDim.x, (int)blockIdx.x); pg8::Unit u0;
    if (!S.next(0, u0)) return 0;
    const int gid0 = u0.pm >> 3, pmlo = u0.pm & 7; bool ok = true;
    for (int i = 1;; ++i) { pg8::Unit u; if (!S.next(i, u)) break; ok = ok && ((u.pm & 7) == pmlo) && ((u.pm >> 3) >= gid0) && ((u.pm >> 3) < gid0 + 4); }
    const int r = tid >> 1, half = tid & 1;
#pragma unroll
    for (int slot = 0; slot < 4; ++slot) { const int pm = (gid0 + slot) * 8 + pmlo;
        if (pm < M / 256) { const f32x4* p = (const f32x4*)(ssq + ((size_t)pm * 256 + r) * 32 + 16 * half); float sm = 0.f;
#pragma unroll
            for (int i = 0; i < 4; ++i) { const f32x4 v = p[i]; sm += (v[0] + v[1]) + (v[2] + v[3]); }
            sm += __shfl_xor(sm, 1);
            if (half == 0) tbl[slot * 256 + r] = ok ? 1.0f / sqrtf(sm * (1.0f / DM) + EPS) : __builtin_nanf(""); } }
    return gid0;
}
#ifndef RESID_WGM
#define RESID_WGM 4
#endif
__device__ __forceinline__ void build_mix_tbl(const float* ssq_att, const float* ssq_ssm, LAS float* ftab, int tid) {
    pg8::StaticOrder S; S.init(M, DM, (int)gridDim.x, (int)blockIdx.x, RESID_WGM);
    unsigned used = 0u; bool ok = true;
    const int r = tid >> 1, half = tid & 1;
    for (int i = 0;; ++i) { pg8::Unit u; if (!S.next(i, u)) break;
        const int slot = (u.pm >> 2) & 3; ok = ok && !((used >> slot) & 1u) && i < 4; used |= 1u << slot;
        const size_t row = (size_t)u.pm * 256 + r;
        const f32x4* ps = (const f32x4*)(ssq_ssm + row * 32 + 16 * half); float sg = 0.f;
#pragma unroll
        for (int k = 0; k < 4; ++k) { const f32x4 v = ps[k]; sg += (v[0] + v[1]) + (v[2] + v[3]); }
        const f32x4* pa = (const f32x4*)(ssq_att + row * 8); const f32x4 a0 = pa[0], a1 = pa[1];
        const float sa = ((a0[0] + a0[1]) + (a0[2] + a0[3])) + ((a1[0] + a1[1]) + (a1[2] + a1[3]));
        const float rg = 1.0f / sqrtf(sg * (1.0f / 512.f) + EPS), ra = 1.0f / sqrtf(sa * (1.0f / 1024.f) + EPS);
        const float rg_other = __shfl_xor(rg, 1);
        if (half == 0) { const float qn = __builtin_nanf("");
            ftab[slot * 768 + r] = ok ? ra / rg : qn; ftab[slot * 768 + 256 + r] = ok ? rg / rg_other : qn; ftab[slot * 768 + 512 + r] = ok ? rg_other : qn; } }
}
#ifndef PH_MASK
#define PH_MASK 0xFF
#endif
#define IN(k) (((PH_MASK >> (k)) & 1) && kargs()->ph_lo <= (k) && (k) < kargs()->ph_hi)
#ifndef PROBE_DUP
#define PROBE_DUP 0
#endif
#define REPS(k) for (int rep_ = 0; rep_ < (((PROBE_DUP) >> (k)) & 1) + 1; ++rep_)

__global__ void __launch_bounds__(NT, 2) mk_fwd(Args args) {
    extern __shared__ __attribute__((aligned(16))) unsigned char lds_raw[];
    LAS unsigned char* lds = (LAS unsigned char*)lds_raw;
    const int wv = __builtin_amdgcn_readfirstlane(threadIdx.x >> 6);
    { const int tid = threadIdx.x;
      for (int u = tid; u < (LDS_BYTES - RING_BYTES) / 4; u += NT) ((LAS unsigned*)(lds + RING_BYTES))[u] = 0u;
      __syncthreads();
      if (args.use_bar) { unsigned* bar = (unsigned*)(args.ws + WS_CTL) + CW_BAR; (void)xcd_barrier_post(bar, (volatile LAS unsigned*)(lds + MISC_OFF) + 8);
          if (tid == 0) { const unsigned xcc = xb_xcc_id(), team = blockIdx.x & 7u;
              (void)__hip_atomic_fetch_max(&bar[XB_TMAX(team)], xcc + 1u, __ATOMIC_RELAXED, __HIP_MEMORY_SCOPE_AGENT);
              (void)__hip_atomic_fetch_max(&bar[XB_TMIN(team)], 16u - xcc, __ATOMIC_RELAXED, __HIP_MEMORY_SCOPE_AGENT); } } }

    if ((PH_MASK & 1) && kargs()->do_pro) {
        CArgs* A = kargs(); const int tid = tid_of(wv), lane = tid & 63, wave = __builtin_amdgcn_readfirstlane(tid >> 6); const int G = gridDim.x, vcu = vcu_of(blockIdx.x, G);
        Ptrs P;
        P.x = A->in[0]; P.norm_mix = A->in[1]; P.w_in = A->in[2]; P.q_gain = A->in[3]; P.k_gain = A->in[4]; P.conv_w = A->in[5]; P.conv_b = A->in[6]; P.dt_bias = A->in[7];
        P.a_log = A->in[8]; P.d_skip = A->in[9]; P.attn_gain = A->in[10]; P.ssm_gain = A->in[11]; P.w_out = A->in[12]; P.norm_ffn = A->in[13]; P.w_gate = A->in[14]; P.w_up = A->in[15]; P.w_down = A->in[16];
        P.out = A->out; P.ws = A->ws;
        REPS(0) { prologue(P, lds, vcu, G, wave, lane); grid_bar(lds); } }
    team_setup(lds);

    for (int l = kargs()->l_lo; l < kargs()->l_hi; ++l) {
#define WSP(off) (kargs()->ws + (off))
#define BUF_X ((bf16*)kargs()->out)
#define BUF_V ((bf16*)WSP(WS_XB1))
#define BUF_Z ((bf16*)WSP(WS_XB0))
#define CS_BUF ((bf16*)((unsigned char*)kargs()->out + 128 * MiB))
#define SSQ(k) ((float*)WSP(WS_SSQ + (k)))
        REPS(1) if (IN(1)) {
            { const int tid = tid_of(wv), lane = tid & 63, wave = __builtin_amdgcn_readfirstlane(tid >> 6); const int G = gridDim.x;
              dt_pass(BUF_X, (const bf16*)WSP(WS_WDT) + (size_t)l * 16 * DM, SSQ(SSQ_X0), (float*)WSP(WS_DT), vcu_of(blockIdx.x, G), G, wave, lane, lds); __syncthreads(); }
            pg8::Gemm g{BUF_X, (const bf16*)WSP(WS_WIN) + (size_t)l * NPROJ * DM, M, NPROJ, DM, DM, DM}; pg8::StaticOrder S; S.init(M, NPROJ, (int)gridDim.x, (int)blockIdx.x);
            int gid0;
            { const int tid = tid_of(wv); gid0 = build_rstd_tbl(SSQ(SSQ_X0), (LAS float*)(lds + TBL_OFF), NPROJ, tid);
              if (tid < 256) ((LAS float*)(lds + GAIN_OFF))[tid] = (tid < 128) ? kargs()->in[3][l * HD + tid] * pg8::QSCALE : kargs()->in[4][l * HD + tid - 128];
              __syncthreads(); }
            pg8::EpiProj E{(bf16*)WSP(WS_PROJ), NPROJ, SSQ(SSQ_X0), 1.0f / DM, (const LAS float*)(lds + GAIN_OFF), (LAS float*)(lds + XCH_OFF), (const LAS float*)(lds + TBL_OFF), gid0, PROJ_TOFF};
            pg8::gemm_phase<pg8::EpiProj, pg8::StaticOrder, true, true>(lds, g, S, E, wv);
            team_bar(lds);
        }
        REPS(2) { if (IN(2)) {
            const int tid = tid_of(wv); const int G = gridDim.x;
            ssd::conv_prepass((const bf16*)WSP(WS_PROJ), CS_BUF, kargs()->in[5] + (size_t)l * 4 * CONV_DIM, kargs()->in[6] + (size_t)l * CONV_DIM, vcu_of(blockIdx.x, G), G, tid, lds);
            { att::bf16x8_t qf[8]; v4u kr0, kr1, vr0, vr1; const bf16* proj = (const bf16*)WSP(WS_PROJ);
#define ATT_DECODE(i_, b_, h_, qb_) const int lo_##b_ = (i_) & 255, b_ = ((lo_##b_ >> 5) << 1) | ((lo_##b_ >> 3) & 1), h_ = lo_##b_ & 7, qb_ = 7 - 2 * ((i_) >> 8) - ((lo_##b_ >> 4) & 1)
              const int vcu = vcu_of(blockIdx.x, G);
              { const int i0 = vcu < BATCH * NH * 8 ? vcu : 0; ATT_DECODE(i0, b0, h0, qb0); ATT_LOAD_HEAD(b0, h0, qb0); }
              for (int i = vcu; i < BATCH * NH * 8; i += G) { ATT_DECODE(i, b, h, qb);
                  const int i2 = (i + G < BATCH * NH * 8) ? i + G : i; ATT_DECODE(i2, b2, h2, qb2);
                  att::attn_unit(proj, BUF_V, SSQ(SSQ_ATT), b, h, qb, lds, tid, qf, kr0, kr1, vr0, vr1, b2, h2, qb2); } }
#undef ATT_DECODE
            team_bar(lds);
        }
        if (IN(3)) {
            CArgs* A = kargs(); const int tid = tid_of(wv); const int G = gridDim.x;
            for (int i = vcu_of(blockIdx.x, G); i < BATCH * SNH; i += G) { const int b = i >> 4, head = i & 15;
                ssd::ssd_unit((const bf16*)WSP(WS_PROJ) + (size_t)(b >> 1) * PROJ_TOFF, CS_BUF, (const float*)WSP(WS_DT), BUF_V, SSQ(SSQ_SSM),
                            A->in[7][l * SNH + head], -__expf(A->in[8][l * SNH + head]), A->in[9][l * SNH + head], b, head, lds, tid); }
            team_bar(lds);
        } }
        if (IN(5)) {
            pg8::Gemm g{BUF_V, (const bf16*)WSP(WS_WOUT) + (size_t)l * DM * DM, M, DM, DM, DM, DM}; pg8::KSegOrder S; S.init(M, DM, (int)gridDim.x, (int)blockIdx.x, RESID_WGM);
            { const int tid = tid_of(wv); build_mix_tbl(SSQ(SSQ_ATT), SSQ(SSQ_SSM), (LAS float*)(lds + FTAB_OFF), tid); __syncthreads(); }
            pg8::EpiResid<true> E{BUF_X, BUF_Z, kargs()->out, SSQ(SSQ_X1), DM, 0, (const LAS float*)(lds + FTAB_OFF)};
            pg8::gemm_phase<pg8::EpiResid<true>, pg8::KSegOrder, true, true>(lds, g, S, E, wv);
            team_bar(lds);
        }
        REPS(6) if (IN(6)) {
            pg8::Gemm g{BUF_Z, (const bf16*)WSP(WS_WGU) + (size_t)l * 2 * DFF * DM, M, 2 * DFF, DM, DM, DM}; pg8::StaticOrder S; S.init(M, 2 * DFF, (int)gridDim.x, (int)blockIdx.x);
            int gid0;
            { const int tid = tid_of(wv); gid0 = build_rstd_tbl(SSQ(SSQ_X1), (LAS float*)(lds + TBL_OFF), 2 * DFF, tid); __syncthreads(); }
            pg8::EpiSwiGLU E{(bf16*)WSP(WS_PROJ), DFF_LD, SSQ(SSQ_X1), 1.0f / DM, (const LAS float*)(lds + TBL_OFF), gid0};
            pg8::gemm_phase<pg8::EpiSwiGLU, pg8::StaticOrder, true, true>(lds, g, S, E, wv);
            if (l + 1 == DEPTH) grid_bar(lds); else team_bar(lds);
        }
        if (IN(7)) {
            pg8::Gemm g{(const bf16*)WSP(WS_PROJ), (const bf16*)WSP(WS_WDN) + (size_t)l * DM * DFF_LD, M, DM, DFF, DFF_LD, DFF_LD}; pg8::StaticOrder S; S.init(M, DM, (int)gridDim.x, (int)blockIdx.x, RESID_WGM);
            pg8::EpiResid<false> E{BUF_Z, BUF_X, kargs()->out, SSQ(SSQ_X0), DM, (l + 1 == DEPTH) ? 1 : 0, (const LAS float*)nullptr};
            pg8::gemm_phase<pg8::EpiResid<false>, pg8::StaticOrder, true, true>(lds, g, S, E, wv);
            if (l + 1 < kargs()->l_hi) team_bar(lds);
        }
    }
#undef IN
}

extern "C" void kernel_launch(void* const* d_in, const int* in_sizes, int n_in, void* d_out, int out_size, void* d_ws, size_t ws_size, hipStream_t stream) {
    static int grid = 0;
    if (grid == 0) {
        if (n_in != 17 || in_sizes[0] != M * DM || out_size != M * DM || ws_size < WS_END) { fprintf(stderr, "kernel_launch: shape/workspace mismatch (n_in %d, in0 %d, out %d, ws %zu < %zu); nothing launched\n", n_in, n_in > 0 ? in_sizes[0] : -1, out_size, ws_size, (size_t)WS_END); grid = -1; return; }
        int dev = 0, cus = 0, per_cu = 0;
        if (hipGetDevice(&dev) != hipSuccess || hipDeviceGetAttribute(&cus, hipDeviceAttributeMultiprocessorCount, dev) != hipSuccess) { grid = -1; return; }
        if (hipFuncSetAttribute((const void*)mk_fwd, hipFuncAttributeMaxDynamicSharedMemorySize, LDS_BYTES) != hipSuccess) { fprintf(stderr, "kernel_launch: hipFuncSetAttribute failed\n"); grid = -1; return; }
        if (hipOccupancyMaxActiveBlocksPerMultiprocessor(&per_cu, (const void*)mk_fwd, NT, LDS_BYTES) != hipSuccess || per_cu < 1) fprintf(stderr, "kernel_launch: note: occupancy query reports %d\n", per_cu);
        (void)hipGetLastError();
        grid = cus;
    }
    if (grid < 0) return;
    if (hipMemsetAsync((char*)d_ws, 0, ZERO_BYTES, stream) != hipSuccess) { fprintf(stderr, "kernel_launch: memset failed\n"); return; }
    Args a{};
    for (int i = 0; i < 17; ++i) a.in[i] = (const float*)d_in[i];
    a.out = (float*)d_out; a.ws = (unsigned char*)d_ws;
#if MK_ONE_LAUNCH
    a.l_lo = 0; a.l_hi = DEPTH; a.ph_lo = 1; a.ph_hi = N_PHASES + 1; a.do_pro = 1; a.use_bar = 1;
    hipLaunchKernelGGL(mk_fwd, dim3(grid), dim3(NT), LDS_BYTES, stream, a);
#else
    a.use_bar = 0;
    a.do_pro = 1; a.l_lo = 0; a.l_hi = 0; a.ph_lo = 0; a.ph_hi = 0;
    hipLaunchKernelGGL(mk_fwd, dim3(grid), dim3(NT), LDS_BYTES, stream, a);
    a.do_pro = 0;
    for (int l = 0; l < DEPTH; ++l)
        for (int ph = 1; ph <= N_PHASES; ++ph) { a.l_lo = l; a.l_hi = l + 1; a.ph_lo = ph; a.ph_hi = ph + 1;
            hipLaunchKernelGGL(mk_fwd, dim3(grid), dim3(NT), LDS_BYTES, stream, a); }
#endif
    const hipError_t le = hipPeekAtLastError();
    if (le != hipSuccess) fprintf(stderr, "kernel_launch: launch failed: %s\n", hipGetErrorName(le));
}
```

Before: 12.42 ms.

## Drop team barriers for grid barriers and restructure SiLU epilogues with exp2/rcp

New measurement: 12.30 ms. Within noise of the previous version (-1.0%).

```diff
diff --git a/kernel.hip b/kernel.hip
--- a/kernel.hip
+++ b/kernel.hip
@@ -42,6 +42,8 @@
 
 __device__ __forceinline__ unsigned cvt_pk_bf16(float lo, float hi) { unsigned r; asm volatile("v_cvt_pk_bf16_f32 %0, %1, %2" : "=v"(r) : "v"(lo), "v"(hi)); return r; }
 constexpr float RMS_EPS = 1e-6f;
+__device__ __forceinline__ float xsum32(float s) { return s + __shfl_xor(s, 32); }
+__device__ __forceinline__ float xsum16(float s) { return s + __shfl_xor(s, 16); }
 __device__ __forceinline__ float row_sumsq32(const float* ssq, int row) { const f32x4* p = (const f32x4*)(ssq + (size_t)row * 32); float s = 0.f;
 #pragma unroll
     for (int i = 0; i < 8; ++i) { const f32x4 v = p[i]; s += (v[0] + v[1]) + (v[2] + v[3]); }
@@ -52,12 +54,11 @@
 constexpr float QSCALE = 0.08838834764831845f * 1.4426950408889634f;
 struct EpiProj {
     static constexpr bool PERM = true, AFTER_DRAIN = false, RESCALE = false;
-    bf16_t* O; int ldc; const float* ssq; float inv_n; const PG8_LAS float* gains; PG8_LAS float* xch; const PG8_LAS float* tbl; int gid0; size_t toff;
+    bf16_t* O; int ldc; const float* ssq; float inv_n; const PG8_LAS float* gains; PG8_LAS float* xch; const PG8_LAS float* tbl; int gid0;
     __device__ __forceinline__ float rstd_of(const Unit& u, int rloc, int row) const { return tbl[(((u.pm >> 3) - gid0) & 3) * 256 + rloc]; }
     __device__ __forceinline__ void operator()(const f32x4 (&acc)[2][2][4][2], const Unit& u, int wr, int wc, int fr, int fq) const {
         asm volatile("" : "+v"(fr), "+v"(fq));
         const int row0 = u.pm * BM + wr * 64 + fr, col0 = u.pn * BM + wc * 32 + 8 * fq;
-        bf16_t* const Ob = O + (size_t)(u.pm >> 4) * toff;
         if (u.pn < 8) {
 #pragma unroll
             for (int ai = 0; ai < 2; ++ai)
@@ -66,7 +67,7 @@
 #pragma unroll
                     for (int bj = 0; bj < 2; ++bj) { const f32x4 a = acc[ai][bj][m][0], b = acc[ai][bj][m][1];
                         float ss = ((a[0] * a[0] + a[1] * a[1]) + (a[2] * a[2] + a[3] * a[3])) + ((b[0] * b[0] + b[1] * b[1]) + (b[2] * b[2] + b[3] * b[3]));
-                        ss += __shfl_xor(ss, 16); ss += __shfl_xor(ss, 32);
+                        ss = xsum32(xsum16(ss));
                         if (fq == 0) xch[(rloc * 2 + bj) * 4 + wc] = ss; } }
             asm volatile("s_waitcnt lgkmcnt(0)" ::: "memory"); __builtin_amdgcn_s_barrier(); asm volatile("" ::: "memory");
             const PG8_LAS float* gp = gains + ((u.pn < 4) ? 0 : 128) + wc * 32 + 8 * fq;
@@ -75,10 +76,10 @@
             for (int ai = 0; ai < 2; ++ai)
 #pragma unroll
                 for (int m = 0; m < 4; ++m) { const int rloc = ai * HALF + wr * 64 + m * 16 + fr, row = row0 + ai * HALF + m * 16; const float rs = rstd_of(u, rloc, row);
-                    bf16_t* rowp = Ob + (size_t)row * ldc + col0;
+                    bf16_t* rowp = O + (size_t)row * ldc + col0;
 #pragma unroll
                     for (int bj = 0; bj < 2; ++bj) { const f32x4 p = *(const PG8_LAS f32x4*)(xch + (rloc * 2 + bj) * 4); const float tot = (p[0] + p[1]) + (p[2] + p[3]);
-                        const float hr = rs / sqrtf(tot * rs * rs * (1.0f / 128.0f) + RMS_EPS);
+                        const float hr = rs * __builtin_amdgcn_rsqf(tot * (rs * rs) * (1.0f / 128.0f) + RMS_EPS);
                         const f32x4 v0 = acc[ai][bj][m][0] * hr * g0, v1 = acc[ai][bj][m][1] * hr * g1;
                         u32x4 w; w.x = cvt_pk_bf16(v0[0], v0[1]); w.y = cvt_pk_bf16(v0[2], v0[3]); w.z = cvt_pk_bf16(v1[0], v1[1]); w.w = cvt_pk_bf16(v1[2], v1[3]);
                         *(u32x4*)(rowp + bj * HALF) = w; } }
@@ -87,11 +88,20 @@
         for (int ai = 0; ai < 2; ++ai)
 #pragma unroll
             for (int m = 0; m < 4; ++m) { const int row = row0 + ai * HALF + m * 16; const float rs = rstd_of(u, ai * HALF + wr * 64 + m * 16 + fr, row);
-                bf16_t* rowp = Ob + (size_t)row * ldc + col0;
-#pragma unroll
-                for (int bj = 0; bj < 2; ++bj) { f32x4 v0 = acc[ai][bj][m][0] * rs, v1 = acc[ai][bj][m][1] * rs;
-#pragma unroll
-                    for (int j = 0; j < 4; ++j) { v0[j] = v0[j] * __builtin_amdgcn_rcpf(1.0f + __expf(-v0[j])); v1[j] = v1[j] * __builtin_amdgcn_rcpf(1.0f + __expf(-v1[j])); }
+                bf16_t* rowp = O + (size_t)row * ldc + col0;
+#pragma unroll
+                for (int bj = 0; bj < 2; ++bj) { const float rsl = rs * -1.4426950408889634f; f32x4 e0 = acc[ai][bj][m][0] * rsl, e1 = acc[ai][bj][m][1] * rsl;
+                    __builtin_amdgcn_sched_barrier(0);
+#pragma unroll
+                    for (int j = 0; j < 4; ++j) { e0[j] = __builtin_amdgcn_exp2f(e0[j]); e1[j] = __builtin_amdgcn_exp2f(e1[j]); }
+                    __builtin_amdgcn_sched_barrier(0);
+                    e0 = e0 + 1.0f; e1 = e1 + 1.0f;
+                    f32x4 v0 = acc[ai][bj][m][0] * rs, v1 = acc[ai][bj][m][1] * rs;
+                    __builtin_amdgcn_sched_barrier(0);
+#pragma unroll
+                    for (int j = 0; j < 4; ++j) { e0[j] = __builtin_amdgcn_rcpf(e0[j]); e1[j] = __builtin_amdgcn_rcpf(e1[j]); }
+                    __builtin_amdgcn_sched_barrier(0);
+                    v0 = v0 * e0; v1 = v1 * e1;
                     u32x4 w; w.x = cvt_pk_bf16(v0[0], v0[1]); w.y = cvt_pk_bf16(v0[2], v0[3]); w.z = cvt_pk_bf16(v1[0], v1[1]); w.w = cvt_pk_bf16(v1[2], v1[3]);
                     *(u32x4*)(rowp + bj * HALF) = w; } }
         } else {
@@ -99,7 +109,7 @@
         for (int ai = 0; ai < 2; ++ai)
 #pragma unroll
             for (int m = 0; m < 4; ++m) { const int row = row0 + ai * HALF + m * 16; const float rs = rstd_of(u, ai * HALF + wr * 64 + m * 16 + fr, row);
-                bf16_t* rowp = Ob + (size_t)row * ldc + col0;
+                bf16_t* rowp = O + (size_t)row * ldc + col0;
 #pragma unroll
                 for (int bj = 0; bj < 2; ++bj) { const f32x4 v0 = acc[ai][bj][m][0] * rs, v1 = acc[ai][bj][m][1] * rs;
                     u32x4 w; w.x = cvt_pk_bf16(v0[0], v0[1]); w.y = cvt_pk_bf16(v0[2], v0[3]); w.z = cvt_pk_bf16(v1[0], v1[1]); w.w = cvt_pk_bf16(v1[2], v1[3]);
@@ -117,11 +127,21 @@
         for (int ai = 0; ai < 2; ++ai)
 #pragma unroll
             for (int m = 0; m < 4; ++m) { const int row = row0 + ai * HALF + m * 16; const float rs = tbl[(((u.pm >> 3) - gid0) & 3) * 256 + ai * HALF + wr * 64 + m * 16 + fr];
-                const f32x4 g0 = acc[ai][0][m][0] * rs, g1 = acc[ai][0][m][1] * rs, u0 = acc[ai][1][m][0] * rs, u1 = acc[ai][1][m][1] * rs;
-                float h[8];
-#pragma unroll
-                for (int j = 0; j < 4; ++j) { h[j] = silu_f(g0[j]) * u0[j]; h[4 + j] = silu_f(g1[j]) * u1[j]; }
-                u32x4 w; w.x = cvt_pk_bf16(h[0], h[1]); w.y = cvt_pk_bf16(h[2], h[3]); w.z = cvt_pk_bf16(h[4], h[5]); w.w = cvt_pk_bf16(h[6], h[7]);
+                const float rsl = rs * -1.4426950408889634f, rs2 = rs * rs;
+                const f32x4 g0 = acc[ai][0][m][0], g1 = acc[ai][0][m][1], u0 = acc[ai][1][m][0], u1 = acc[ai][1][m][1];
+                f32x4 e0 = g0 * rsl, e1 = g1 * rsl;
+                __builtin_amdgcn_sched_barrier(0);
+#pragma unroll
+                for (int j = 0; j < 4; ++j) { e0[j] = __builtin_amdgcn_exp2f(e0[j]); e1[j] = __builtin_amdgcn_exp2f(e1[j]); }
+                __builtin_amdgcn_sched_barrier(0);
+                e0 = e0 + 1.0f; e1 = e1 + 1.0f;
+                const f32x4 p0 = (g0 * u0) * rs2, p1 = (g1 * u1) * rs2;
+                __builtin_amdgcn_sched_barrier(0);
+#pragma unroll
+                for (int j = 0; j < 4; ++j) { e0[j] = __builtin_amdgcn_rcpf(e0[j]); e1[j] = __builtin_amdgcn_rcpf(e1[j]); }
+                __builtin_amdgcn_sched_barrier(0);
+                const f32x4 h0 = p0 * e0, h1 = p1 * e1;
+                u32x4 w; w.x = cvt_pk_bf16(h0[0], h0[1]); w.y = cvt_pk_bf16(h0[2], h0[3]); w.z = cvt_pk_bf16(h1[0], h1[1]); w.w = cvt_pk_bf16(h1[2], h1[3]);
                 *(u32x4*)(O + (size_t)row * ldc + col0) = w; }
     }
 };
@@ -162,7 +182,7 @@
                     s += (a0[0] * a0[0] + a0[1] * a0[1]) + (a0[2] * a0[2] + a0[3] * a0[3]) + (a1[0] * a1[0] + a1[1] * a1[1]) + (a1[2] * a1[2] + a1[3] * a1[3]);
                     if (final_f32) { *(f32x4*)(outf + off) = a0; *(f32x4*)(outf + off + 4) = a1; }
                     else { u32x4 w; w.x = cvt_pk_bf16(a0[0], a0[1]); w.y = cvt_pk_bf16(a0[2], a0[3]); w.z = cvt_pk_bf16(a1[0], a1[1]); w.w = cvt_pk_bf16(a1[2], a1[3]); *(u32x4*)(xb + off) = w; } }
-                s += __shfl_xor(s, 16); s += __shfl_xor(s, 32);
+                s = xsum32(xsum16(s));
                 if (fq == 0) ssq_out[(size_t)row * 32 + u.pn * 4 + wc] = s; }
         }
     }
@@ -323,8 +343,6 @@
 static_assert(WS_WIN + (size_t)DEPTH * NPROJ * DM * 2 <= WS_WOUT && WS_WOUT + (size_t)DEPTH * DM * DM * 2 <= WS_WGU && WS_WGU + (size_t)DEPTH * 2 * DFF * DM * 2 <= WS_WDN, "ws map b");
 static_assert(WS_WDN + (size_t)DEPTH * DM * DFF_LD * 2 <= WS_XB0 && WS_XB0 + (size_t)M * DM * 2 <= WS_XB1 && WS_XB1 + (size_t)M * DM * 2 <= WS_PROJ && WS_PROJ + (size_t)M * DFF_LD * 2 <= WS_SSQ, "ws map c");
 constexpr int CW_BAR = 4096;
-constexpr size_t PROJ_TOFF = (size_t)4096 * (DFF_LD - NPROJ);
-static_assert(DFF_LD >= NPROJ, "proj team slices");
 
 constexpr int RING_BYTES = 131072;
 constexpr int XCH_OFF = RING_BYTES + 1024;
@@ -362,11 +380,7 @@
 #define XB_XGEN(j)  (2304 + 64 * (j))
 #define XB_TOP      3328
 #define XB_TOPGEN   3392
-#define XB_TSUB(j)  (3456 + 64 * (j))
-#define XB_TGEN(j)  (3968 + 64 * (j))
-#define XB_TMAX(j)  (4480 + 64 * (j))
-#define XB_TMIN(j)  (4992 + 64 * (j))
-#define XCD_BAR_WORDS 5504
+#define XCD_BAR_WORDS 3456
 #define XB_SPIN_CAP (1u << 18)
 
 __device__ __forceinline__ unsigned xb_ld(unsigned* p)              { return __hip_atomic_load(p, __ATOMIC_RELAXED, __HIP_MEMORY_SCOPE_AGENT); }
@@ -533,10 +547,10 @@
 }
 
 #define ATT_LOAD_HEAD(b_, h_, qb_) do { int tz_ = tid; asm volatile("" : "+v"(tz_)); const int ln_ = tz_ & 63, wv_ = __builtin_amdgcn_readfirstlane(tz_ >> 6); \
-        const size_t rb_ = (size_t)(b_) * SEQ; const int t0_ = 256 * (qb_); const bf16* pj_ = proj + (size_t)((b_) >> 1) * PROJ_TOFF; \
-        const bf16* qp_ = pj_ + (rb_ + t0_ + 32 * wv_ + (ln_ & 31)) * NPROJ + (h_) * HD + 8 * (ln_ >> 5); \
+        const size_t rb_ = (size_t)(b_) * SEQ; const int t0_ = 256 * (qb_); \
+        const bf16* qp_ = proj + (rb_ + t0_ + 32 * wv_ + (ln_ & 31)) * NPROJ + (h_) * HD + 8 * (ln_ >> 5); \
         _Pragma("unroll") for (int ks_ = 0; ks_ < 8; ++ks_) qf[ks_] = *(const bf16x8*)(qp_ + 16 * ks_); \
-        const bf16* kp_ = pj_ + (rb_ + (tz_ >> 4) + 64 * (t0_ / 64 + 3)) * NPROJ + COL_K + (h_) * HD + 8 * (tz_ & 15); \
+        const bf16* kp_ = proj + (rb_ + (tz_ >> 4) + 64 * (t0_ / 64 + 3)) * NPROJ + COL_K + (h_) * HD + 8 * (tz_ & 15); \
         kr0 = *(const v4u*)kp_; kr1 = *(const v4u*)(kp_ + (size_t)32 * NPROJ); vr0 = *(const v4u*)(kp_ + (COL_V - COL_K)); vr1 = *(const v4u*)(kp_ + (size_t)32 * NPROJ + (COL_V - COL_K)); } while (0)
 __device__ __forceinline__ void attn_unit(const bf16* proj, bf16* mix, float* ssq_att, int b, int h, int qb, LAS unsigned char* lds, int tid,
                                           bf16x8 (&qf)[8], v4u& kr0, v4u& kr1, v4u& vr0, v4u& vr1, int nb, int nh, int nqb) {
@@ -555,7 +569,7 @@
 #pragma unroll
       for (int t = 0; t < 2; ++t) vbase[t] = off_b(8 * t + 4 * hh + q4, 2 * blk + (p >> 1)) + 8 * (p & 1); }
     const int srow = tid >> 4, sch = tid & 15;
-    const bf16* kg0 = proj + (size_t)(b >> 1) * PROJ_TOFF + (rowbase + srow) * NPROJ + COL_K + h * HD + 8 * sch;
+    const bf16* kg0 = proj + (rowbase + srow) * NPROJ + COL_K + h * HD + 8 * sch;
     const unsigned soff0 = off_b(srow, sch), soff1 = off_b(srow + 32, sch);
     const int nt = t0 / 64 + 4;
     __syncthreads();
@@ -613,7 +627,7 @@
       for (int c = 0; c < 4; ++c)
 #pragma unroll
           for (int r = 0; r < 16; ++r) ss += oT[c][r] * oT[c][r];
-      ss += __shfl_xor(ss, 32);
+      ss = pg8::xsum32(ss);
       const size_t row = rowbase + q0 + qi;
       if (hh == 0) ssq_att[row * 8 + h] = ss;
       bf16* op = mix + row * DM + h * HD + 8 * hh;
@@ -644,15 +658,13 @@
 #define SSD_BAR() do { asm volatile("s_waitcnt lgkmcnt(0)" ::: "memory"); __builtin_amdgcn_s_barrier(); asm volatile("" ::: "memory"); } while (0)
 
 __device__ __forceinline__ void conv_prepass(const bf16* proj, bf16* cs, const float* conv_w, const float* conv_b, int vcu, int G, int tid, LAS unsigned char* lds) {
-    constexpr int NIT_ALL = (M / 8) * (CSW / 8), NIT_TEAM = NIT_ALL / 8;
-    const bool teams = (G == 256);
-    const int gt = teams ? (vcu >> 5) * NIT_TEAM + (vcu & 31) * NT + tid : vcu * NT + tid, NGT = teams ? 32 * NT : G * NT, NIT = teams ? ((vcu >> 5) + 1) * NIT_TEAM : NIT_ALL;
+    const int gt = vcu * NT + tid, NGT = G * NT; constexpr int NIT = (M / 8) * (CSW / 8);
     LAS float* wl = (LAS float*)lds;
     __syncthreads();
     for (int i = tid; i < 5 * CONV_DIM / 4; i += NT) ((LAS f32x4*)wl)[i] = (i < CONV_DIM) ? ((const f32x4*)conv_w)[i] : ((const f32x4*)conv_b)[i - CONV_DIM];
     __syncthreads();
     v4u nraw[11];
-#define CP_LOAD(it_) do { const int ch_ = (it_) % (CSW / 8), rb_ = (it_) / (CSW / 8); const int row0_ = 8 * rb_, t0_ = row0_ % SEQ; const bf16* src_ = proj + (size_t)row0_ * NPROJ + (size_t)(row0_ >> 12) * PROJ_TOFF + COL_XBC + 8 * ch_; \
+#define CP_LOAD(it_) do { const int ch_ = (it_) % (CSW / 8), rb_ = (it_) / (CSW / 8); const int row0_ = 8 * rb_, t0_ = row0_ % SEQ; const bf16* src_ = proj + (size_t)row0_ * NPROJ + COL_XBC + 8 * ch_; \
         _Pragma("unroll") for (int i_ = 0; i_ < 11; ++i_) { if (t0_ - 3 + i_ >= 0) nraw[i_] = *(const v4u*)(src_ + (ptrdiff_t)(i_ - 3) * NPROJ); else { nraw[i_].x = 0u; nraw[i_].y = 0u; nraw[i_].z = 0u; nraw[i_].w = 0u; } } } while (0)
     if (gt < NIT) CP_LOAD(gt);
     for (int it = gt; it < NIT; it += NGT) {
@@ -677,8 +689,16 @@
             for (int k = 0; k < 4; ++k) { const v4u u = raw[i + k];
                 o[0] += cw[k][0] * bflo(u.x); o[1] += cw[k][1] * bfhi(u.x); o[2] += cw[k][2] * bflo(u.y); o[3] += cw[k][3] * bfhi(u.y);
                 o[4] += cw[k][4] * bflo(u.z); o[5] += cw[k][5] * bfhi(u.z); o[6] += cw[k][6] * bflo(u.w); o[7] += cw[k][7] * bfhi(u.w); }
-#pragma unroll
-            for (int j = 0; j < 8; ++j) o[j] = o[j] * __builtin_amdgcn_rcpf(1.0f + __expf(-o[j]));
+            { float e[8];
+              __builtin_amdgcn_sched_barrier(0);
+#pragma unroll
+              for (int j = 0; j < 8; ++j) e[j] = __builtin_amdgcn_exp2f(o[j] * -1.4426950408889634f);
+              __builtin_amdgcn_sched_barrier(0);
+#pragma unroll
+              for (int j = 0; j < 8; ++j) e[j] = __builtin_amdgcn_rcpf(1.0f + e[j]);
+              __builtin_amdgcn_sched_barrier(0);
+#pragma unroll
+              for (int j = 0; j < 8; ++j) o[j] = o[j] * e[j]; }
             v4u w; w.x = cvtpk(o[0], o[1]); w.y = cvtpk(o[2], o[3]); w.z = cvtpk(o[4], o[5]); w.w = cvtpk(o[6], o[7]);
             *(v4u*)(cs + (size_t)(row0 + i) * CSW + 8 * ch) = w; }
     }
@@ -798,7 +818,7 @@
               for (int g4 = 0; g4 < 4; g4 += 2) {
                   const auto rx = __builtin_amdgcn_permlane32_swap(wq[g4].x, wq[g4 + 1].x, false, false); const auto ry = __builtin_amdgcn_permlane32_swap(wq[g4].y, wq[g4 + 1].y, false, false);
                   v4u w; w.x = rx[0]; w.y = ry[0]; w.z = rx[1]; w.w = ry[1]; *(v4u*)(op + 8 * g4) = w; }
-              ss += __shfl_xor(ss, 32);
+              ss = pg8::xsum32(ss);
               if (hh == 0) ssq_ssm[row * 32 + head * 2 + pb] = ss; }
             SSD_BAR();
         }
@@ -861,33 +881,6 @@
     CArgs* A = kargs(); if (!A->use_bar) return;
     XcdBarrier b; b.bar = (unsigned*)(A->ws + WS_CTL) + CW_BAR; b.x = xb_xcc_id(); b.st = (volatile LAS unsigned*)(lds + MISC_OFF) + 8;
     xcd_barrier(b);
-}
-__device__ __forceinline__ void team_setup(LAS unsigned char* lds) {
-    CArgs* A = kargs(); if (!A->use_bar) return;
-    volatile LAS unsigned* st = (volatile LAS unsigned*)(lds + MISC_OFF) + 8;
-    if (threadIdx.x == 0) { unsigned* bar = (unsigned*)(A->ws + WS_CTL) + CW_BAR; bool fast = (gridDim.x == 256u) && A->do_pro;
-#pragma unroll
-        for (unsigned t = 0; t < 8; ++t) { const unsigned mx = xb_ld(&bar[XB_TMAX(t)]), mn = xb_ld(&bar[XB_TMIN(t)]); fast = fast && mx != 0u && (mx + mn == 17u); }
-        st[2] = fast ? 1u : 2u; }
-    __syncthreads();
-}
-__device__ __forceinline__ void team_bar(LAS unsigned char* lds) {
-    CArgs* A = kargs(); if (!A->use_bar) return;
-    volatile LAS unsigned* st = (volatile LAS unsigned*)(lds + MISC_OFF) + 8;
-    if (st[2] != 1u) { grid_bar(lds); return; }
-    asm volatile("s_waitcnt vmcnt(0)" ::: "memory");
-    __syncthreads();
-    if (threadIdx.x == 0) {
-        unsigned* bar = (unsigned*)(A->ws + WS_CTL) + CW_BAR; const unsigned team = blockIdx.x & 7u, nteam = gridDim.x >> 3;
-        __builtin_amdgcn_s_waitcnt(0);
-        const unsigned old = xb_add(&bar[XB_TSUB(team)], 1u);
-        const unsigned gen = old / nteam;
-        if (old + 1u == (gen + 1u) * nteam) xb_add(&bar[XB_TGEN(team)], 1u);
-        else XB_SPIN(xb_ld(&bar[XB_TGEN(team)]) == gen, bar);
-        __builtin_amdgcn_fence(__ATOMIC_ACQUIRE, "agent");
-        asm volatile("s_waitcnt vmcnt(0)" ::: "memory");
-    }
-    __syncthreads();
 }
 __device__ __forceinline__ int build_rstd_tbl(const float* ssq, LAS float* tbl, int N_, int tid) {
     pg8::StaticOrder S; S.init(M, N_, (int)gridDim.x, (int)blockIdx.x); pg8::Unit u0;
@@ -940,10 +933,7 @@
     { const int tid = threadIdx.x;
       for (int u = tid; u < (LDS_BYTES - RING_BYTES) / 4; u += NT) ((LAS unsigned*)(lds + RING_BYTES))[u] = 0u;
       __syncthreads();
-      if (args.use_bar) { unsigned* bar = (unsigned*)(args.ws + WS_CTL) + CW_BAR; (void)xcd_barrier_post(bar, (volatile LAS unsigned*)(lds + MISC_OFF) + 8);
-          if (tid == 0) { const unsigned xcc = xb_xcc_id(), team = blockIdx.x & 7u;
-              (void)__hip_atomic_fetch_max(&bar[XB_TMAX(team)], xcc + 1u, __ATOMIC_RELAXED, __HIP_MEMORY_SCOPE_AGENT);
-              (void)__hip_atomic_fetch_max(&bar[XB_TMIN(team)], 16u - xcc, __ATOMIC_RELAXED, __HIP_MEMORY_SCOPE_AGENT); } } }
+      if (args.use_bar) (void)xcd_barrier_post((unsigned*)(args.ws + WS_CTL) + CW_BAR, (volatile LAS unsigned*)(lds + MISC_OFF) + 8); }
 
     if ((PH_MASK & 1) && kargs()->do_pro) {
         CArgs* A = kargs(); const int tid = tid_of(wv), lane = tid & 63, wave = __builtin_amdgcn_readfirstlane(tid >> 6); const int G = gridDim.x, vcu = vcu_of(blockIdx.x, G);
@@ -952,7 +942,6 @@
         P.a_log = A->in[8]; P.d_skip = A->in[9]; P.attn_gain = A->in[10]; P.ssm_gain = A->in[11]; P.w_out = A->in[12]; P.norm_ffn = A->in[13]; P.w_gate = A->in[14]; P.w_up = A->in[15]; P.w_down = A->in[16];
         P.out = A->out; P.ws = A->ws;
         REPS(0) { prologue(P, lds, vcu, G, wave, lane); grid_bar(lds); } }
-    team_setup(lds);
 
     for (int l = kargs()->l_lo; l < kargs()->l_hi; ++l) {
 #define WSP(off) (kargs()->ws + (off))
@@ -969,36 +958,33 @@
             { const int tid = tid_of(wv); gid0 = build_rstd_tbl(SSQ(SSQ_X0), (LAS float*)(lds + TBL_OFF), NPROJ, tid);
               if (tid < 256) ((LAS float*)(lds + GAIN_OFF))[tid] = (tid < 128) ? kargs()->in[3][l * HD + tid] * pg8::QSCALE : kargs()->in[4][l * HD + tid - 128];
               __syncthreads(); }
-            pg8::EpiProj E{(bf16*)WSP(WS_PROJ), NPROJ, SSQ(SSQ_X0), 1.0f / DM, (const LAS float*)(lds + GAIN_OFF), (LAS float*)(lds + XCH_OFF), (const LAS float*)(lds + TBL_OFF), gid0, PROJ_TOFF};
+            pg8::EpiProj E{(bf16*)WSP(WS_PROJ), NPROJ, SSQ(SSQ_X0), 1.0f / DM, (const LAS float*)(lds + GAIN_OFF), (LAS float*)(lds + XCH_OFF), (const LAS float*)(lds + TBL_OFF), gid0};
             pg8::gemm_phase<pg8::EpiProj, pg8::StaticOrder, true, true>(lds, g, S, E, wv);
-            team_bar(lds);
+            grid_bar(lds);
         }
         REPS(2) { if (IN(2)) {
             const int tid = tid_of(wv); const int G = gridDim.x;
             ssd::conv_prepass((const bf16*)WSP(WS_PROJ), CS_BUF, kargs()->in[5] + (size_t)l * 4 * CONV_DIM, kargs()->in[6] + (size_t)l * CONV_DIM, vcu_of(blockIdx.x, G), G, tid, lds);
             { att::bf16x8_t qf[8]; v4u kr0, kr1, vr0, vr1; const bf16* proj = (const bf16*)WSP(WS_PROJ);
-#define ATT_DECODE(i_, b_, h_, qb_) const int lo_##b_ = (i_) & 255, b_ = ((lo_##b_ >> 5) << 1) | ((lo_##b_ >> 3) & 1), h_ = lo_##b_ & 7, qb_ = 7 - 2 * ((i_) >> 8) - ((lo_##b_ >> 4) & 1)
-              const int vcu = vcu_of(blockIdx.x, G);
-              { const int i0 = vcu < BATCH * NH * 8 ? vcu : 0; ATT_DECODE(i0, b0, h0, qb0); ATT_LOAD_HEAD(b0, h0, qb0); }
-              for (int i = vcu; i < BATCH * NH * 8; i += G) { ATT_DECODE(i, b, h, qb);
-                  const int i2 = (i + G < BATCH * NH * 8) ? i + G : i; ATT_DECODE(i2, b2, h2, qb2);
-                  att::attn_unit(proj, BUF_V, SSQ(SSQ_ATT), b, h, qb, lds, tid, qf, kr0, kr1, vr0, vr1, b2, h2, qb2); } }
-#undef ATT_DECODE
-            team_bar(lds);
+              { const int i0 = (int)blockIdx.x < BATCH * NH * 8 ? (int)blockIdx.x : 0; const int bh = i0 % 128, qb = 7 - i0 / 128; ATT_LOAD_HEAD(bh >> 3, bh & 7, qb); }
+              for (int i = blockIdx.x; i < BATCH * NH * 8; i += G) { const int bh = i % 128, qb = 7 - i / 128;
+                  const int i2 = (i + G < BATCH * NH * 8) ? i + G : i; const int bh2 = i2 % 128, qb2 = 7 - i2 / 128;
+                  att::attn_unit(proj, BUF_V, SSQ(SSQ_ATT), bh >> 3, bh & 7, qb, lds, tid, qf, kr0, kr1, vr0, vr1, bh2 >> 3, bh2 & 7, qb2); } }
+            grid_bar(lds);
         }
         if (IN(3)) {
             CArgs* A = kargs(); const int tid = tid_of(wv); const int G = gridDim.x;
             for (int i = vcu_of(blockIdx.x, G); i < BATCH * SNH; i += G) { const int b = i >> 4, head = i & 15;
-                ssd::ssd_unit((const bf16*)WSP(WS_PROJ) + (size_t)(b >> 1) * PROJ_TOFF, CS_BUF, (const float*)WSP(WS_DT), BUF_V, SSQ(SSQ_SSM),
+                ssd::ssd_unit((const bf16*)WSP(WS_PROJ), CS_BUF, (const float*)WSP(WS_DT), BUF_V, SSQ(SSQ_SSM),
                             A->in[7][l * SNH + head], -__expf(A->in[8][l * SNH + head]), A->in[9][l * SNH + head], b, head, lds, tid); }
-            team_bar(lds);
+            grid_bar(lds);
         } }
         if (IN(5)) {
             pg8::Gemm g{BUF_V, (const bf16*)WSP(WS_WOUT) + (size_t)l * DM * DM, M, DM, DM, DM, DM}; pg8::KSegOrder S; S.init(M, DM, (int)gridDim.x, (int)blockIdx.x, RESID_WGM);
             { const int tid = tid_of(wv); build_mix_tbl(SSQ(SSQ_ATT), SSQ(SSQ_SSM), (LAS float*)(lds + FTAB_OFF), tid); __syncthreads(); }
             pg8::EpiResid<true> E{BUF_X, BUF_Z, kargs()->out, SSQ(SSQ_X1), DM, 0, (const LAS float*)(lds + FTAB_OFF)};
             pg8::gemm_phase<pg8::EpiResid<true>, pg8::KSegOrder, true, true>(lds, g, S, E, wv);
-            team_bar(lds);
+            grid_bar(lds);
         }
         REPS(6) if (IN(6)) {
             pg8::Gemm g{BUF_Z, (const bf16*)WSP(WS_WGU) + (size_t)l * 2 * DFF * DM, M, 2 * DFF, DM, DM, DM}; pg8::StaticOrder S; S.init(M, 2 * DFF, (int)gridDim.x, (int)blockIdx.x);
@@ -1006,13 +992,13 @@
             { const int tid = tid_of(wv); gid0 = build_rstd_tbl(SSQ(SSQ_X1), (LAS float*)(lds + TBL_OFF), 2 * DFF, tid); __syncthreads(); }
             pg8::EpiSwiGLU E{(bf16*)WSP(WS_PROJ), DFF_LD, SSQ(SSQ_X1), 1.0f / DM, (const LAS float*)(lds + TBL_OFF), gid0};
             pg8::gemm_phase<pg8::EpiSwiGLU, pg8::StaticOrder, true, true>(lds, g, S, E, wv);
-            if (l + 1 == DEPTH) grid_bar(lds); else team_bar(lds);
+            grid_bar(lds);
         }
         if (IN(7)) {
             pg8::Gemm g{(const bf16*)WSP(WS_PROJ), (const bf16*)WSP(WS_WDN) + (size_t)l * DM * DFF_LD, M, DM, DFF, DFF_LD, DFF_LD}; pg8::StaticOrder S; S.init(M, DM, (int)gridDim.x, (int)blockIdx.x, RESID_WGM);
             pg8::EpiResid<false> E{BUF_Z, BUF_X, kargs()->out, SSQ(SSQ_X0), DM, (l + 1 == DEPTH) ? 1 : 0, (const LAS float*)nullptr};
             pg8::gemm_phase<pg8::EpiResid<false>, pg8::StaticOrder, true, true>(lds, g, S, E, wv);
-            if (l + 1 < kargs()->l_hi) team_bar(lds);
+            if (l + 1 < kargs()->l_hi) grid_bar(lds);
         }
     }
 #undef IN
```
